# Optimization experiments

Hardware: AMD Instinct MI355X
Metric: run time of the kernel (lower is better)

Reference implementation:

```python
"""One inference step of a hybrid diffusion / flow-matching backbone (2 trunk layers).

Each layer is a single pre-RMSNorm, adaLN-modulated mixer sub-layer whose mixing width
(D_MIX = 2048) is split into two parallel head groups reading the same normalised input:
  * group A (1024 wide): grouped-query attention, 8 query heads / 4 kv heads of dim 128,
    per-head RMS-normalised q/k, 2-D axial rotary on latent tokens (row = t // GRID_W,
    col = t % GRID_W), bidirectional, swept in 128-query blocks;
  * group B (1024 wide): bidirectional Hyena order-2 gated long convolution (3 projections
    through a centred width-3 depthwise conv, implicit per-channel filters from an FFN over
    sinusoidal position features times an exponential-decay window, one forward and one
    backward filter combined into a centred filter, applied via rfft/irfft of length 2L).
One combined input projection produces q|k|v|gate_att|hyena(x0,x1,v)|gate_hy; each branch
is multiplied by SiLU of its own gate path (Mamba-style widening), the two branches are
concatenated and passed through one output projection; residual add scaled by the adaLN gate.
Context tokens (prefix of the same trunk) are modulated by c_ctx and read only context;
latent tokens are modulated by c and attend in one softmax to latent keys + cached context keys;
the Hyena branch treats context and latent as separate sequences.

Inputs:
  x_prompt (BATCH, SEQ, D_MODEL)          context tokens of new requests
  x_sample (DEC_BATCH, DEC_SEQ, D_MODEL)  noisy latent tokens (grid width GRID_W)
  cache_k  (DEC_BATCH, DEPTH, PAST_LEN, N_KV_HEADS, HEAD_DIM)  cached context keys (normed, no rotary)
  cache_v  (DEC_BATCH, DEPTH, PAST_LEN, N_KV_HEADS, HEAD_DIM)  cached context values
  c (DEC_BATCH, D_MODEL) conditioning vectors; c_ctx (D_MODEL,) learned context modulation vector
  followed by the per-layer weights (stacked over DEPTH) and the final norm gain.
Outputs (tuple):
  y_prompt (BATCH, SEQ, D_MODEL)
  y_sample (DEC_BATCH, DEC_SEQ, D_MODEL)
  new_k    (BATCH, DEPTH, SEQ, N_KV_HEADS, HEAD_DIM)
  new_v    (BATCH, DEPTH, SEQ, N_KV_HEADS, HEAD_DIM)
"""
import math
import jax, jax.numpy as jnp
from jax import lax

D_MODEL = 2048
BATCH = 16
SEQ = 256
DEPTH = 2
DEC_BATCH = 2
DEC_SEQ = 1024
PAST_LEN = 512

GRID_W = 64
D_ATT = 1024
D_HY = 1024
D_MIX = D_ATT + D_HY
HEAD_DIM = 128
N_HEADS = D_ATT // HEAD_DIM
N_KV_HEADS = 4
GROUP = N_HEADS // N_KV_HEADS
D_KV = N_KV_HEADS * HEAD_DIM
Q_BLOCK = 128
ROPE_THETA = 10000.0
ROPE_PAIRS_AXIS = HEAD_DIM // 4
SHORT_CONV = 3
POS_BANDS = 16
POS_EMB = 1 + 2 * POS_BANDS
FILT_HID = 64
DECAY_TARGET = 1e-2
FAST_DECAY_PCT = 0.3
SLOW_DECAY_PCT = 1.5
DECAY_SHIFT = 0.05
EPS = 1e-6
SPLIT_Q = D_ATT
SPLIT_K = SPLIT_Q + D_KV
SPLIT_V = SPLIT_K + D_KV
SPLIT_GA = SPLIT_V + D_ATT
SPLIT_HY = SPLIT_GA + 3 * D_HY
D_IN = SPLIT_HY + D_HY


def rmsnorm(x, g):
    x32 = x.astype(jnp.float32)
    y = x32 * lax.rsqrt(jnp.mean(x32 * x32, axis=-1, keepdims=True) + EPS)
    return (y * g.astype(jnp.float32)).astype(x.dtype)


def rope_tables(n_tokens):
    rows = n_tokens // GRID_W
    t = jnp.arange(rows * GRID_W)
    row = (t // GRID_W).astype(jnp.float32)
    col = (t % GRID_W).astype(jnp.float32)
    inv_freq = ROPE_THETA ** (-jnp.arange(ROPE_PAIRS_AXIS, dtype=jnp.float32) / ROPE_PAIRS_AXIS)
    ang = jnp.concatenate([row[:, None] * inv_freq, col[:, None] * inv_freq], axis=-1)
    return jnp.cos(ang), jnp.sin(ang)


def apply_rope(x, cos, sin):
    xr = x.reshape(x.shape[:-1] + (HEAD_DIM // 2, 2))
    x0, x1 = xr[..., 0], xr[..., 1]
    c = cos[None, :, None, :].astype(x.dtype)
    s = sin[None, :, None, :].astype(x.dtype)
    out = jnp.stack([x0 * c - x1 * s, x0 * s + x1 * c], axis=-1)
    return out.reshape(x.shape)


def attend(q, k, v):
    B, Lq = q.shape[0], q.shape[1]
    nb = Lq // Q_BLOCK
    scale = 1.0 / math.sqrt(HEAD_DIM)
    qb = q.reshape(B, nb, Q_BLOCK, N_KV_HEADS, GROUP, HEAD_DIM).transpose(1, 0, 2, 3, 4, 5)

    def one_block(qblk):
        s = jnp.einsum('bqkgd,bskd->bkgqs', qblk, k).astype(jnp.float32) * scale
        p = jax.nn.softmax(s, axis=-1).astype(v.dtype)
        return jnp.einsum('bkgqs,bskd->bqkgd', p, v)

    o = lax.map(one_block, qb)
    return o.transpose(1, 0, 2, 3, 4, 5).reshape(B, Lq, D_ATT)


def short_conv(u, w, b):
    up = jnp.pad(u, ((0, 0), (1, 1), (0, 0)))
    return w[0] * up[:, :-2] + w[1] * up[:, 1:-1] + w[2] * up[:, 2:] + b


def implicit_filter(L, f_w1, f_b1, f_w2, f_b2, f_w3, f_freq):
    f32 = jnp.float32
    tpos = jnp.arange(L, dtype=f32)
    t_norm = tpos / max(L - 1, 1)
    w = 2.0 * math.pi * tpos / L
    bands = jnp.linspace(1e-4, POS_BANDS - 1, POS_BANDS, dtype=f32)
    z = jnp.concatenate([t_norm[:, None], jnp.cos(w[:, None] * bands), -jnp.sin(w[:, None] * bands)], axis=-1)
    freq = f_freq.astype(f32)
    hdn = jnp.sin(freq * (z @ f_w1.astype(f32) + f_b1.astype(f32)))
    hdn = jnp.sin(freq * (hdn @ f_w2.astype(f32) + f_b2.astype(f32)))
    h = hdn @ f_w3.astype(f32)
    max_decay = math.log(DECAY_TARGET) / FAST_DECAY_PCT
    min_decay = math.log(DECAY_TARGET) / SLOW_DECAY_PCT
    deltas = jnp.abs(jnp.linspace(min_decay, max_decay, D_HY, dtype=f32))
    deltas = jnp.concatenate([deltas, deltas])
    h = h * (jnp.exp(-t_norm[:, None] * deltas) + DECAY_SHIFT)
    h_f, h_b = h[:, :D_HY], h[:, D_HY:]
    return jnp.concatenate([h_f[:1] + h_b[:1], h_f[1:], jnp.zeros((1, D_HY), f32), h_b[1:][::-1]], axis=0)


def hyena(u_in, conv_w, conv_b, f_w1, f_b1, f_w2, f_b2, f_w3, f_freq, hy_bias):
    L = u_in.shape[1]
    u = short_conv(u_in, conv_w, conv_b)
    x0, x1, vv = jnp.split(u, 3, axis=-1)
    z = vv * x1
    filt = implicit_filter(L, f_w1, f_b1, f_w2, f_b2, f_w3, f_freq)
    zf = jnp.fft.rfft(z.astype(jnp.float32), n=2 * L, axis=1)
    hf = jnp.fft.rfft(filt, axis=0)
    y = jnp.fft.irfft(zf * hf[None], n=2 * L, axis=1)[:, :L]
    y = y.astype(z.dtype) + hy_bias * z
    return x0 * y


def mixer_layer(x, mod, rope, ctx_kv, norm_g, w_in, q_g, k_g, conv_w, conv_b,
                f_w1, f_b1, f_w2, f_b2, f_w3, f_freq, hy_bias, w_out):
    B, L, _ = x.shape
    shift, scale, gate = jnp.split(mod, 3, axis=-1)
    h = rmsnorm(x, norm_g) * (1.0 + scale) + shift
    proj = h @ w_in
    q, k, v, g_att, hy_in, g_hy = jnp.split(proj, [SPLIT_Q, SPLIT_K, SPLIT_V, SPLIT_GA, SPLIT_HY], axis=-1)
    q = rmsnorm(q.reshape(B, L, N_HEADS, HEAD_DIM), q_g)
    k = rmsnorm(k.reshape(B, L, N_KV_HEADS, HEAD_DIM), k_g)
    v = v.reshape(B, L, N_KV_HEADS, HEAD_DIM)
    if rope is None:
        kv_out = (k, v)
        k_all, v_all = k, v
    else:
        cos, sin = rope
        q = apply_rope(q, cos, sin)
        k = apply_rope(k, cos, sin)
        k_all = jnp.concatenate([k, ctx_kv[0]], axis=1)
        v_all = jnp.concatenate([v, ctx_kv[1]], axis=1)
        kv_out = None
    att = attend(q, k_all, v_all) * jax.nn.silu(g_att)
    hy = hyena(hy_in, conv_w, conv_b, f_w1, f_b1, f_w2, f_b2, f_w3, f_freq, hy_bias) * jax.nn.silu(g_hy)
    out = jnp.concatenate([att, hy], axis=-1) @ w_out
    return x + gate * out, kv_out


def setup_inputs(seed: int = 0) -> dict:
    key = jax.random.key(seed)
    ks = jax.random.split(key, 26)

    def nrm(k, shape, s):
        return jax.random.normal(k, shape, jnp.float32) * s

    return {
        "x_prompt": nrm(ks[0], (BATCH, SEQ, D_MODEL), 1.0),
        "x_sample": nrm(ks[1], (DEC_BATCH, DEC_SEQ, D_MODEL), 1.0),
        "cache_k": nrm(ks[2], (DEC_BATCH, DEPTH, PAST_LEN, N_KV_HEADS, HEAD_DIM), 1.0),
        "cache_v": nrm(ks[3], (DEC_BATCH, DEPTH, PAST_LEN, N_KV_HEADS, HEAD_DIM), 1.0),
        "c": nrm(ks[4], (DEC_BATCH, D_MODEL), 1.0),
        "c_ctx": nrm(ks[5], (D_MODEL,), 1.0),
        "norm_g": 1.0 + nrm(ks[6], (DEPTH, D_MODEL), 0.1),
        "w_ada": nrm(ks[7], (DEPTH, D_MODEL, 3 * D_MODEL), 0.02),
        "b_ada": nrm(ks[8], (DEPTH, 3 * D_MODEL), 0.01),
        "w_in": nrm(ks[9], (DEPTH, D_MODEL, D_IN), D_MODEL ** -0.5),
        "q_norm_g": 1.0 + nrm(ks[10], (DEPTH, HEAD_DIM), 0.1),
        "k_norm_g": 1.0 + nrm(ks[11], (DEPTH, HEAD_DIM), 0.1),
        "conv_w": nrm(ks[12], (DEPTH, SHORT_CONV, 3 * D_HY), 0.5),
        "conv_b": nrm(ks[13], (DEPTH, 3 * D_HY), 0.02),
        "filt_w1": nrm(ks[14], (DEPTH, POS_EMB, FILT_HID), POS_EMB ** -0.5),
        "filt_b1": nrm(ks[15], (DEPTH, FILT_HID), 0.02),
        "filt_w2": nrm(ks[16], (DEPTH, FILT_HID, FILT_HID), FILT_HID ** -0.5),
        "filt_b2": nrm(ks[17], (DEPTH, FILT_HID), 0.02),
        "filt_w3": nrm(ks[18], (DEPTH, FILT_HID, 2 * D_HY), 0.02),
        "filt_freq": 1.0 + nrm(ks[19], (DEPTH, FILT_HID), 0.1),
        "hy_bias": nrm(ks[20], (DEPTH, D_HY), 0.1),
        "w_out": nrm(ks[21], (DEPTH, D_MIX, D_MODEL), D_MIX ** -0.5),
        "final_norm_g": 1.0 + nrm(ks[22], (D_MODEL,), 0.1),
    }


def reference(x_prompt, x_sample, cache_k, cache_v, c, c_ctx, norm_g, w_ada, b_ada, w_in,
              q_norm_g, k_norm_g, conv_w, conv_b, filt_w1, filt_b1, filt_w2, filt_b2,
              filt_w3, filt_freq, hy_bias, w_out, final_norm_g):
    rope = rope_tables(x_sample.shape[1])
    ctx = x_prompt
    lat = x_sample
    ks_out = []
    vs_out = []
    for l in range(DEPTH):
        lw = (norm_g[l], w_in[l], q_norm_g[l], k_norm_g[l], conv_w[l], conv_b[l],
              filt_w1[l], filt_b1[l], filt_w2[l], filt_b2[l], filt_w3[l], filt_freq[l],
              hy_bias[l], w_out[l])
        mod_ctx = (jax.nn.silu(c_ctx) @ w_ada[l] + b_ada[l])[None, None, :]
        mod_lat = (jax.nn.silu(c) @ w_ada[l] + b_ada[l])[:, None, :]
        ctx, kv = mixer_layer(ctx, mod_ctx, None, None, *lw)
        ks_out.append(kv[0])
        vs_out.append(kv[1])
        lat, _ = mixer_layer(lat, mod_lat, rope, (cache_k[:, l], cache_v[:, l]), *lw)
    y_prompt = rmsnorm(ctx, final_norm_g)
    y_sample = rmsnorm(lat, final_norm_g)
    new_k = jnp.stack(ks_out, axis=1)
    new_v = jnp.stack(vs_out, axis=1)
    return (y_prompt, y_sample, new_k, new_v)
```

## Files before the change

kernel.hip:

```cpp
#include <hip/hip_runtime.h>
#include <hip/hip_cooperative_groups.h>
#include <cstdio>
#include <cstdint>
namespace cg = cooperative_groups;

#define LAS __attribute__((address_space(3)))
typedef unsigned short bf16_t;
typedef short bf16x8 __attribute__((ext_vector_type(8)));
typedef float f32x4 __attribute__((ext_vector_type(4)));
typedef float f32x2 __attribute__((ext_vector_type(2)));
typedef unsigned u32x4 __attribute__((ext_vector_type(4)));
typedef unsigned u32x2 __attribute__((ext_vector_type(2)));

constexpr int DM = 2048, NCTX = 4096, NLAT = 2048, NTOK = 6144, DIN = 7168;
constexpr int CS = 256, LS = 1024, PAST = 512, KVL = LS + PAST;
constexpr int HD = 128, NKV = 4, DHY = 1024, DKV = 512;
constexpr int OFF_K = 1024, OFF_V = 1536, OFF_GA = 2048, OFF_HY = 3072, OFF_GH = 6144;
constexpr float EPS = 1e-6f;
constexpr size_t OUT_NK = (size_t)NTOK * DM, OUT_NV = OUT_NK + (size_t)16 * 2 * CS * DKV;
constexpr int NW = 8, NT = NW * 64;
#define DUP_P0 0
#define DUP_PA 0
#define DUP_PB 0
#define DUP_PC 0
#define DUP_PD 0
#define DUP_ATT 0
#define DUP_HY 0
#define DUP_SYNC 0
constexpr int MODP = 8;

constexpr size_t al256(size_t x) { return (x + 255) / 256 * 256; }
constexpr size_t WS_WIN = 0;
constexpr size_t WS_WOUT = WS_WIN + (size_t)2 * DIN * DM * 2;
constexpr size_t WS_HM = WS_WOUT + (size_t)2 * DM * DM * 2;
constexpr size_t WS_P = WS_HM + (size_t)NTOK * DM * 2;
constexpr size_t WS_KL = WS_P + (size_t)NTOK * DIN * 2;
constexpr size_t WS_VL = WS_KL + (size_t)2 * 2 * KVL * DKV * 2;
constexpr size_t WS_XB = WS_VL + (size_t)2 * 2 * KVL * DKV * 2;
constexpr size_t WS_MODP = WS_XB + (size_t)NTOK * DM * 4;
constexpr size_t WS_MODF = WS_MODP + (size_t)2 * MODP * 3 * 3 * DM * 4;
constexpr size_t WS_T = WS_MODF + (size_t)2 * 3 * 3 * DM * 4;
constexpr size_t T_LAYER = (size_t)DHY * (512 + 2048);
constexpr size_t WS_ROPE = WS_T + 2 * T_LAYER * 2;
constexpr size_t WS_BAR = WS_ROPE + (size_t)LS * 64 * 2 * 4;
constexpr size_t WS_END = WS_BAR + 16384;

constexpr int RING_BYTES = 131072, XCH_OFF = RING_BYTES, MISC_OFF = XCH_OFF + 8192, LDS_BYTES = 147456;

struct Params {
    const float* in[23];
    float* out;
    unsigned char* ws;
};

__device__ __forceinline__ unsigned f2bf(float f) { unsigned u = __builtin_bit_cast(unsigned, f); return (u + 0x7fffu + ((u >> 16) & 1u)) >> 16; }
__device__ __forceinline__ unsigned pk2(float lo, float hi) { return f2bf(lo) | (f2bf(hi) << 16); }
__device__ __forceinline__ float bf2f(unsigned short v) { return __builtin_bit_cast(float, (unsigned)v << 16); }
__device__ __forceinline__ float bflo(unsigned v) { return __builtin_bit_cast(float, v << 16); }
__device__ __forceinline__ float bfhi(unsigned v) { return __builtin_bit_cast(float, v & 0xffff0000u); }
__device__ __forceinline__ float silu_f(float x) { return x * __builtin_amdgcn_rcpf(1.f + __expf(-x)); }
__device__ __forceinline__ unsigned cvt_pk(float lo, float hi) { unsigned r; asm volatile("v_cvt_pk_bf16_f32 %0, %1, %2" : "=v"(r) : "v"(lo), "v"(hi)); return r; }
__device__ __forceinline__ float shx(float v, int m, int lane) { return __builtin_bit_cast(float, __builtin_amdgcn_ds_bpermute((lane ^ m) << 2, __builtin_bit_cast(int, v))); }
__device__ __forceinline__ float wave_sum(float v, int lane) {
#pragma unroll
    for (int o = 1; o < 64; o <<= 1) v += shx(v, o, lane);
    return v;
}
#define LDS_WAIT() asm volatile("s_waitcnt lgkmcnt(0)" ::: "memory")

namespace pg8 {
constexpr int BM = 256, BK = 64, HALF = 128, HTB = HALF * BK * 2, STAGE_BYTES = 8 * HTB, NXCD = 8, WGM = 8;
__host__ __device__ __forceinline__ int lds_byte(int r, int c) { const int st = (r >> 4) * 2 + (c >> 5), rr = r & 15, cc = c & 31, ob = rr * 64 + cc * 2; return st * 1024 + (ob ^ (((ob >> 9) & 1) << 5)); }
__host__ __device__ __forceinline__ void stage_rc(int b, int& R, int& C) { const int st = b / 1024, sb = b % 1024, swz = sb ^ (((sb >> 9) & 1) << 5); R = (st >> 1) * 16 + swz / 64; C = (st & 1) * 32 + (swz % 64) / 2; }
__host__ __device__ __forceinline__ int perm32(int rho) { const int n = rho >> 4, i = rho & 15; return 8 * (i >> 2) + 4 * n + (i & 3); }
struct Unit { int pm, pn; };
struct Gemm { const bf16_t* A; const bf16_t* Bt; int M, N, K; };
struct StaticOrder {
    int nM, nN, nwg, G, c;
    __device__ void init(int M, int N, int G_, int c_) { nM = M / BM; nN = N / BM; nwg = nM * nN; G = G_; c = c_; }
    __device__ bool next(int i, Unit& u) const {
        const long L = (long)i * G + c; if (L >= nwg) return false;
        int wgid = (int)L; { const int q = nwg / NXCD, r = nwg % NXCD, xcd = wgid % NXCD, off = wgid / NXCD; wgid = (xcd < r ? xcd * (q + 1) : r * (q + 1) + (xcd - r) * q) + off; }
        const int nig = WGM * nN, gid = wgid / nig, fm = gid * WGM, gsz = (nM - fm) < WGM ? (nM - fm) : WGM;
        u.pm = fm + ((wgid % nig) % gsz); u.pn = (wgid % nig) / gsz; return true;
    }
};
template <class Epi, class Sched>
__device__ __forceinline__ void gemm_phase(LAS unsigned char* lds, const Gemm g, const Sched& S, const Epi& E) {
    int tid = threadIdx.x; asm volatile("" : "+v"(tid));
    const int wid = __builtin_amdgcn_readfirstlane(tid >> 6), lane = tid & 63, wr = wid >> 2, wc = wid & 3, fr = lane & 15, fq = lane >> 4;
    const int K = g.K, nt = K / BK;
    unsigned voffA[2], voffB[2];
#pragma unroll
    for (int i = 0; i < 2; ++i) { int R, C; stage_rc(tid * 16 + i * 8192, R, C); const int Rb = Epi::PERM ? ((R & ~31) + perm32(R & 31)) : R;
        voffA[i] = (unsigned)(R * K + C) * 2u; voffB[i] = (unsigned)(Rb * K + C) * 2u; }
    const size_t kstep = (size_t)(BK * 2);
    const size_t hstep = (size_t)HALF * K * 2;
    const size_t tstep = 2 * hstep;
    const unsigned ldsw = (unsigned)wid * 1024u;
    const int aoff = lds_byte(wr * 64 + fr, fq * 8), boff = lds_byte(wc * 32 + fr, fq * 8);
#define PG8_SA(b, h) (((b) * 2 + (h)) * HTB)
#define PG8_SB(b, h) ((4 + (b) * 2 + (h)) * HTB)
#define PG8_STAGE(bufoff, gbase, voff) do { _Pragma("unroll") for (int _i = 0; _i < 2; ++_i) \
        __builtin_amdgcn_global_load_lds((const unsigned*)((const char*)(gbase) + (voff)[_i]), (LAS unsigned*)(lds + (bufoff) + ldsw + _i * 8192), 16, 0, 0); } while (0)
#define PG8_LDA(dst, b, h) do { _Pragma("unroll") for (int m = 0; m < 4; ++m) _Pragma("unroll") for (int k = 0; k < 2; ++k) dst[m][k] = *(const LAS bf16x8*)(lds + PG8_SA(b, h) + aoff + m * 2048 + k * 1024); } while (0)
#define PG8_LDB(dst, b, h) do { _Pragma("unroll") for (int n = 0; n < 2; ++n) _Pragma("unroll") for (int k = 0; k < 2; ++k) dst[n][k] = *(const LAS bf16x8*)(lds + PG8_SB(b, h) + boff + n * 2048 + k * 1024); } while (0)
#define PG8_MMA(ai, bj, At, Bt) do { __builtin_amdgcn_s_setprio(1); _Pragma("unroll") for (int m = 0; m < 4; ++m) _Pragma("unroll") for (int n = 0; n < 2; ++n) _Pragma("unroll") for (int k = 0; k < 2; ++k) \
        acc[ai][bj][m][n] = __builtin_amdgcn_mfma_f32_16x16x32_bf16(Bt[n][k], At[m][k], acc[ai][bj][m][n], 0, 0, 0); __builtin_amdgcn_s_setprio(0); } while (0)
#define PG8_WAIT_V(n) asm volatile("s_waitcnt vmcnt(" #n ")" ::: "memory")
#define PG8_WAIT_L(n) asm volatile("s_waitcnt lgkmcnt(" #n ")" ::: "memory")
#define PG8_BAR __builtin_amdgcn_s_barrier()
#define PG8_SCHED __builtin_amdgcn_sched_barrier(0)
    Unit cur, nxt; int ui = 0;
    if (!S.next(0, cur)) return;
    f32x4 acc[2][2][4][2];
#pragma unroll
    for (int a = 0; a < 2; ++a)
#pragma unroll
        for (int b = 0; b < 2; ++b)
#pragma unroll
            for (int m = 0; m < 4; ++m)
#pragma unroll
                for (int n = 0; n < 2; ++n) acc[a][b][m][n] = (f32x4){0.f, 0.f, 0.f, 0.f};
    bf16x8 At[4][2], B0[2][2], B1[2][2];
    const char* cA = (const char*)g.A + (size_t)cur.pm * tstep; const char* cB = (const char*)g.Bt + (size_t)cur.pn * tstep;
    PG8_STAGE(PG8_SB(0, 0), cB, voffB); PG8_STAGE(PG8_SB(0, 1), cB + hstep, voffB); PG8_STAGE(PG8_SA(0, 0), cA, voffA); PG8_STAGE(PG8_SA(0, 1), cA + hstep, voffA);
    if (wr == 1) PG8_BAR;
    PG8_WAIT_V(2); PG8_BAR;
    PG8_STAGE(PG8_SB(1, 0), cB + kstep, voffB); PG8_STAGE(PG8_SA(1, 0), cA + kstep, voffA); PG8_STAGE(PG8_SB(1, 1), cB + hstep + kstep, voffB);
    PG8_WAIT_V(6); PG8_BAR;
    for (;;) {
        const bool has_next = S.next(ui + 1, nxt);
        const char* nA = has_next ? (const char*)g.A + (size_t)nxt.pm * tstep : cA; const char* nB = has_next ? (const char*)g.Bt + (size_t)nxt.pn * tstep : cB;
        for (int t = 0; t < nt; t += 2) {
            const bool last = (t == nt - 2);
            const char* a1 = cA + (size_t)(t + 1) * kstep;
            const char* a2 = last ? nA : cA + (size_t)(t + 2) * kstep; const char* b2 = last ? nB : cB + (size_t)(t + 2) * kstep;
            const char* a3 = a2 + kstep; const char* b3 = b2 + kstep;
            PG8_LDB(B0, 0, 0); PG8_LDB(B1, 0, 1); PG8_SCHED; PG8_LDA(At, 0, 0); PG8_STAGE(PG8_SA(1, 1), a1 + hstep, voffA);
            PG8_WAIT_V(8); PG8_WAIT_L(0); PG8_BAR; PG8_MMA(0, 0, At, B0); PG8_MMA(0, 1, At, B1); PG8_BAR; PG8_SCHED;
            PG8_LDA(At, 0, 1); PG8_STAGE(PG8_SB(0, 0), b2, voffB); PG8_STAGE(PG8_SB(0, 1), b2 + hstep, voffB); PG8_STAGE(PG8_SA(0, 0), a2, voffA);
            PG8_WAIT_V(8); PG8_WAIT_L(0); PG8_BAR; PG8_MMA(1, 0, At, B0); PG8_MMA(1, 1, At, B1); PG8_BAR; PG8_SCHED;
            PG8_LDB(B0, 1, 0); PG8_LDB(B1, 1, 1); PG8_SCHED; PG8_LDA(At, 1, 0); PG8_STAGE(PG8_SA(0, 1), a2 + hstep, voffA);
            PG8_WAIT_V(8); PG8_WAIT_L(0); PG8_BAR; PG8_MMA(0, 0, At, B0); PG8_MMA(0, 1, At, B1); PG8_BAR; PG8_SCHED;
            PG8_LDA(At, 1, 1); PG8_STAGE(PG8_SB(1, 0), b3, voffB); PG8_STAGE(PG8_SB(1, 1), b3 + hstep, voffB); PG8_STAGE(PG8_SA(1, 0), a3, voffA);
            PG8_WAIT_V(8); PG8_WAIT_L(0); PG8_BAR; PG8_MMA(1, 0, At, B0); PG8_MMA(1, 1, At, B1); PG8_BAR; PG8_SCHED;
        }
        if (wr == 0) PG8_BAR;
        E(acc, cur, wr, wc, fr, fq);
        if (!has_next) break;
#pragma unroll
        for (int a = 0; a < 2; ++a)
#pragma unroll
            for (int b = 0; b < 2; ++b)
#pragma unroll
                for (int m = 0; m < 4; ++m)
#pragma unroll
                    for (int n = 0; n < 2; ++n) acc[a][b][m][n] = (f32x4){0.f, 0.f, 0.f, 0.f};
        cur = nxt; cA = nA; cB = nB; ++ui;
        if (wr == 1) PG8_BAR;
    }
    PG8_WAIT_V(0);
    PG8_BAR;
#undef PG8_SA
#undef PG8_SB
#undef PG8_STAGE
#undef PG8_LDA
#undef PG8_LDB
#undef PG8_MMA
#undef PG8_WAIT_V
#undef PG8_WAIT_L
#undef PG8_BAR
#undef PG8_SCHED
}
}

struct EpiInProj {
    static constexpr bool PERM = true;
    bf16_t* P; bf16_t* KLl; bf16_t* VLl;
    float* out; const float* qg; const float* kg; const float* rope; LAS float* xch; int layer;
    __device__ __forceinline__ void operator()(f32x4 (&acc)[2][2][4][2], const pg8::Unit& u, int wr, int wc, int fr, int fq) const {
        const int pn = u.pn, pm = u.pm;
        const bool lat = pm >= 16;
        asm volatile("" : "+v"(fr), "+v"(fq));
        const int rl0 = wr * 64 + fr, cl0 = wc * 32 + 8 * fq;
        if (pn < 6) {
#pragma unroll
            for (int ai = 0; ai < 2; ++ai)
#pragma unroll
                for (int m = 0; m < 4; ++m)
#pragma unroll
                    for (int bj = 0; bj < 2; ++bj) {
                        const f32x4 a = acc[ai][bj][m][0], b = acc[ai][bj][m][1];
                        float s = (a[0] * a[0] + a[1] * a[1]) + (a[2] * a[2] + a[3] * a[3]) + (b[0] * b[0] + b[1] * b[1]) + (b[2] * b[2] + b[3] * b[3]);
                        s += shx(s, 16, fq * 16 + fr); s += shx(s, 32, fq * 16 + fr);
                        if (fq == 0) xch[((ai * 128 + rl0 + m * 16) * 2 + bj) * 4 + wc] = s;
                    }
            LDS_WAIT(); __builtin_amdgcn_s_barrier(); asm volatile("" ::: "memory");
            const float* gsrc = (pn < 4) ? qg : kg;
            const f32x4 g0 = *(const f32x4*)(gsrc + cl0), g1 = *(const f32x4*)(gsrc + cl0 + 4);
#pragma unroll
            for (int ai = 0; ai < 2; ++ai)
#pragma unroll
                for (int m = 0; m < 4; ++m) {
                    const int rl = ai * 128 + rl0 + m * 16, row = pm * 256 + rl;
#pragma unroll
                    for (int bj = 0; bj < 2; ++bj) {
                        const f32x4 pp = *(const LAS f32x4*)(xch + (rl * 2 + bj) * 4);
                        const float rs = rsqrtf(((pp[0] + pp[1]) + (pp[2] + pp[3])) * (1.f / HD) + EPS);
                        f32x4 v0 = acc[ai][bj][m][0] * rs * g0, v1 = acc[ai][bj][m][1] * rs * g1;
                        if (lat) {
                            const int t = (row - NCTX) & (LS - 1);
                            const f32x4 c0 = *(const f32x4*)(rope + ((size_t)t * 64 + (cl0 >> 1)) * 2), c1 = *(const f32x4*)(rope + ((size_t)t * 64 + (cl0 >> 1) + 2) * 2);
                            f32x4 w0, w1;
                            w0[0] = v0[0] * c0[0] - v0[1] * c0[1]; w0[1] = v0[0] * c0[1] + v0[1] * c0[0]; w0[2] = v0[2] * c0[2] - v0[3] * c0[3]; w0[3] = v0[2] * c0[3] + v0[3] * c0[2];
                            w1[0] = v1[0] * c1[0] - v1[1] * c1[1]; w1[1] = v1[0] * c1[1] + v1[1] * c1[0]; w1[2] = v1[2] * c1[2] - v1[3] * c1[3]; w1[3] = v1[2] * c1[3] + v1[3] * c1[2];
                            v0 = w0; v1 = w1;
                        }
                        u32x4 w; w.x = cvt_pk(v0[0], v0[1]); w.y = cvt_pk(v0[2], v0[3]); w.z = cvt_pk(v1[0], v1[1]); w.w = cvt_pk(v1[2], v1[3]);
                        const int col = pn * 256 + bj * 128 + cl0;
                        if (pn < 4 || !lat) *(u32x4*)(P + (size_t)row * DIN + col) = w;
                        if (pn >= 4) {
                            const int kc = col - OFF_K;
                            if (!lat) { float* o = out + OUT_NK + ((size_t)(pm * 2 + layer) * CS + rl) * DKV + kc; *(f32x4*)o = v0; *(f32x4*)(o + 4) = v1; }
                            else { const int b = (pm - 16) >> 2, t = ((pm - 16) & 3) * 256 + rl; *(u32x4*)(KLl + ((size_t)b * KVL + t) * DKV + kc) = w; }
                        }
                    }
                    asm volatile("" ::: "memory");
                }
        } else {
            const bool is_v = pn < 8, act = (pn >= 8 && pn < 12) || pn >= 24;
#pragma unroll
            for (int ai = 0; ai < 2; ++ai)
#pragma unroll
                for (int m = 0; m < 4; ++m) {
                    const int rl = ai * 128 + rl0 + m * 16, row = pm * 256 + rl;
#pragma unroll
                    for (int bj = 0; bj < 2; ++bj) {
                        f32x4 v0 = acc[ai][bj][m][0], v1 = acc[ai][bj][m][1];
                        if (act) {
#pragma unroll
                            for (int e = 0; e < 4; ++e) { v0[e] = silu_f(v0[e]); v1[e] = silu_f(v1[e]); }
                        }
                        u32x4 w; w.x = cvt_pk(v0[0], v0[1]); w.y = cvt_pk(v0[2], v0[3]); w.z = cvt_pk(v1[0], v1[1]); w.w = cvt_pk(v1[2], v1[3]);
                        const int col = pn * 256 + bj * 128 + cl0;
                        if (!is_v || !lat) *(u32x4*)(P + (size_t)row * DIN + col) = w;
                        if (is_v) {
                            const int vc = col - OFF_V;
                            if (!lat) { float* o = out + OUT_NV + ((size_t)(pm * 2 + layer) * CS + rl) * DKV + vc; *(f32x4*)o = v0; *(f32x4*)(o + 4) = v1; }
                            else { const int b = (pm - 16) >> 2, t = ((pm - 16) & 3) * 256 + rl; *(u32x4*)(VLl + ((size_t)b * KVL + t) * DKV + vc) = w; }
                        }
                    }
                    asm volatile("" ::: "memory");
                }
        }
    }
};
struct EpiOutProj {
    static constexpr bool PERM = true;
    const float* xc; const float* xl; float* xo; const float* modf;
    __device__ __forceinline__ void operator()(f32x4 (&acc)[2][2][4][2], const pg8::Unit& u, int wr, int wc, int fr, int fq) const {
        const int pn = u.pn, pm = u.pm;
        const bool lat = pm >= 16;
        const int j = lat ? 1 + ((pm - 16) >> 2) : 0;
        const float* gate = modf + (size_t)j * 3 * DM + 2 * DM;
        const float* xin = lat ? xl - (size_t)NCTX * DM : xc;
        asm volatile("" : "+v"(fr), "+v"(fq));
        const int rl0 = wr * 64 + fr, cl0 = wc * 32 + 8 * fq;
#pragma unroll
        for (int bj = 0; bj < 2; ++bj) {
            const int col = pn * 256 + bj * 128 + cl0;
            const f32x4 g0 = *(const f32x4*)(gate + col), g1 = *(const f32x4*)(gate + col + 4);
#pragma unroll
            for (int ai = 0; ai < 2; ++ai)
#pragma unroll
                for (int m = 0; m < 4; ++m) {
                    const size_t off = (size_t)(pm * 256 + ai * 128 + rl0 + m * 16) * DM + col;
                    const f32x4 x0 = *(const f32x4*)(xin + off), x1 = *(const f32x4*)(xin + off + 4);
                    *(f32x4*)(xo + off) = x0 + g0 * acc[ai][bj][m][0]; *(f32x4*)(xo + off + 4) = x1 + g1 * acc[ai][bj][m][1];
                }
        }
    }
};

__device__ __forceinline__ void p0_transpose_item(const float* W, int K, int N, bf16_t* WT, LAS float* scr, int item, int lane) {
    const int nblk = N / 32, kb = item / nblk, nb = item % nblk, k0 = 64 * kb, n0 = 32 * nb;
#pragma unroll 8
    for (int i = 0; i < 32; ++i) { const int kk = 2 * i + (lane >> 5); scr[kk * 33 + (lane & 31)] = W[(size_t)(k0 + kk) * N + n0 + (lane & 31)]; }
    LDS_WAIT();
    const int c = lane & 7;
#pragma unroll
    for (int j = 0; j < 4; ++j) { const int n = (lane >> 3) + 8 * j; const LAS float* s = scr + (8 * c) * 33 + n;
        u32x4 o; o.x = pk2(s[0 * 33], s[1 * 33]); o.y = pk2(s[2 * 33], s[3 * 33]); o.z = pk2(s[4 * 33], s[5 * 33]); o.w = pk2(s[6 * 33], s[7 * 33]);
        *(u32x4*)(WT + (size_t)(n0 + n) * K + k0 + 8 * c) = o; }
    LDS_WAIT();
}

template <int DIR>
__device__ __forceinline__ void filter_item(const Params& p, int l, int L, int ci, bf16_t* T, LAS float* scr) {
    int tid = threadIdx.x; asm volatile("" : "+v"(tid));
    const float* w1 = p.in[14] + l * 33 * 64; const float* b1 = p.in[15] + l * 64; const float* w2 = p.in[16] + l * 64 * 64; const float* b2 = p.in[17] + l * 64;
    const float* w3 = p.in[18] + (size_t)l * 64 * 2048; const float* freq = p.in[19] + l * 64;
    LAS float* zf = scr;
    LAS float* h1 = scr + 32 * 33;
    LAS float* h2t = h1 + 32 * 64;
    const int tbase = DIR == 0 ? 1 + 32 * ci : 32 * ci;
    for (int idx = tid; idx < 32 * 33; idx += NT) {
        const int tt = idx / 33, f = idx % 33; const float t = (float)(tbase + tt);
        const float t_norm = t / (float)(L - 1), w = 2.0f * 3.14159265358979323846f * t / (float)L;
        float v;
        if (f == 0) v = t_norm;
        else { const int i = (f - 1) & 15; const float band = 1e-4f + (float)i * ((15.f - 1e-4f) / 15.f); v = f <= 16 ? cosf(w * band) : -sinf(w * band); }
        zf[idx] = v;
    }
    __syncthreads();
    for (int idx = tid; idx < 32 * 64; idx += NT) {
        const int tt = idx >> 6, j = idx & 63; float a = b1[j];
        for (int f = 0; f < 33; ++f) a += zf[tt * 33 + f] * w1[f * 64 + j];
        h1[idx] = sinf(freq[j] * a);
    }
    __syncthreads();
    for (int idx = tid; idx < 32 * 64; idx += NT) {
        const int tt = idx >> 6, j = idx & 63; float a = b2[j];
        for (int i = 0; i < 64; ++i) a += h1[tt * 64 + i] * w2[i * 64 + j];
        h2t[j * 32 + tt] = sinf(freq[j] * a);
    }
    __syncthreads();
    const int c = tid * 2;
    float acc0[32], acc1[32];
#pragma unroll
    for (int tt = 0; tt < 32; ++tt) { acc0[tt] = 0.f; acc1[tt] = 0.f; }
    float e0 = 0.f, e1 = 0.f;
    const bool extra = (DIR == 1 && ci == 0);
    for (int j = 0; j < 64; ++j) {
        const f32x2 wv = *(const f32x2*)(w3 + (size_t)j * 2048 + DIR * 1024 + c);
#pragma unroll
        for (int q = 0; q < 8; ++q) {
            const f32x4 hv = *(const LAS f32x4*)(h2t + j * 32 + q * 4);
#pragma unroll
            for (int e = 0; e < 4; ++e) { acc0[q * 4 + e] += hv[e] * wv[0]; acc1[q * 4 + e] += hv[e] * wv[1]; }
        }
        if (extra) { const f32x2 wf = *(const f32x2*)(w3 + (size_t)j * 2048 + c); const float h0 = h2t[j * 32]; e0 += h0 * wf[0]; e1 += h0 * wf[1]; }
    }
    const float max_decay = logf(1e-2f) / 0.3f, min_decay = logf(1e-2f) / 1.5f;
    const float d0 = fabsf(min_decay + (float)c * ((max_decay - min_decay) / 1023.f)), d1 = fabsf(min_decay + (float)(c + 1) * ((max_decay - min_decay) / 1023.f));
#pragma unroll
    for (int tt = 0; tt < 32; ++tt) {
        const int t = tbase + tt; const float t_norm = (float)t / (float)(L - 1);
        float v0 = acc0[tt] * (__expf(-t_norm * d0) + 0.05f), v1 = acc1[tt] * (__expf(-t_norm * d1) + 0.05f);
        if (DIR == 0 && t >= L) { v0 = 0.f; v1 = 0.f; }
        if (extra && tt == 0) { v0 += e0 * 1.05f + p.in[20][l * DHY + c]; v1 += e1 * 1.05f + p.in[20][l * DHY + c + 1]; }
        acc0[tt] = v0; acc1[tt] = v1;
    }
    const int n0 = DIR == 0 ? L - 32 - 32 * ci : L + 32 * ci;
    bf16_t* r0 = T + (size_t)c * (2 * L) + n0; bf16_t* r1 = r0 + 2 * L;
#pragma unroll
    for (int q = 0; q < 4; ++q) {
        u32x4 a, b;
        if (DIR == 0) {
            a.x = pk2(acc0[31 - (8 * q + 0)], acc0[31 - (8 * q + 1)]); a.y = pk2(acc0[31 - (8 * q + 2)], acc0[31 - (8 * q + 3)]); a.z = pk2(acc0[31 - (8 * q + 4)], acc0[31 - (8 * q + 5)]); a.w = pk2(acc0[31 - (8 * q + 6)], acc0[31 - (8 * q + 7)]);
            b.x = pk2(acc1[31 - (8 * q + 0)], acc1[31 - (8 * q + 1)]); b.y = pk2(acc1[31 - (8 * q + 2)], acc1[31 - (8 * q + 3)]); b.z = pk2(acc1[31 - (8 * q + 4)], acc1[31 - (8 * q + 5)]); b.w = pk2(acc1[31 - (8 * q + 6)], acc1[31 - (8 * q + 7)]);
        } else {
            a.x = pk2(acc0[8 * q + 0], acc0[8 * q + 1]); a.y = pk2(acc0[8 * q + 2], acc0[8 * q + 3]); a.z = pk2(acc0[8 * q + 4], acc0[8 * q + 5]); a.w = pk2(acc0[8 * q + 6], acc0[8 * q + 7]);
            b.x = pk2(acc1[8 * q + 0], acc1[8 * q + 1]); b.y = pk2(acc1[8 * q + 2], acc1[8 * q + 3]); b.z = pk2(acc1[8 * q + 4], acc1[8 * q + 5]); b.w = pk2(acc1[8 * q + 6], acc1[8 * q + 7]);
        }
        *(u32x4*)(r0 + 8 * q) = a; *(u32x4*)(r1 + 8 * q) = b;
    }
    __syncthreads();
}

namespace att {
using s16x4 = __attribute__((ext_vector_type(4))) short;
using f32x16 = __attribute__((ext_vector_type(16))) float;
constexpr int D = 128, QBLK = 32, KVBLK = 64;
constexpr float SCALE = 0.088388347648318440f, THR = 8.f;
constexpr size_t SHM_V = KVBLK * D * 2, SHM_K = KVBLK * D * 2, SHM_ATTN = 2 * SHM_V + 2 * SHM_K + NW * 64 * 4;
#define KSWZ(row, colB) ((row) * 256 + ((colB) ^ (((row) & 7) << 4)))
#define SBAR() __builtin_amdgcn_sched_barrier(0)
__device__ __forceinline__ int crow(int r, int hi) { return (r & 3) + 8 * (r >> 2) + 4 * hi; }
__device__ __forceinline__ void partialSM(f32x16& p0, f32x16& p1, float& m_reg, float& mn, float& alpha) {
  constexpr float C = SCALE * 1.4426950408889634f;
  float pmax = p0[0];
#pragma unroll
  for (int r = 1; r < 16; ++r) pmax = fmaxf(pmax, p0[r]);
#pragma unroll
  for (int r = 0; r < 16; ++r) pmax = fmaxf(pmax, p1[r]);
  { auto rr = __builtin_amdgcn_permlane32_swap(__float_as_uint(pmax), __float_as_uint(pmax), false, false);
    pmax = fmaxf(__uint_as_float(rr[0]), __uint_as_float(rr[1])); }
  if (__builtin_expect(__all(pmax - m_reg <= THR / SCALE), 1)) { mn = m_reg; alpha = 1.f; }
  else { mn = fmaxf(m_reg, pmax); alpha = __builtin_amdgcn_exp2f((m_reg - mn) * C); m_reg = mn; }
  float mnC = -mn * C;
#pragma unroll
  for (int r = 0; r < 16; ++r) p0[r] = fmaf(p0[r], C, mnC);
#pragma unroll
  for (int r = 0; r < 16; ++r) p1[r] = fmaf(p1[r], C, mnC);
#pragma unroll
  for (int r = 0; r < 16; ++r) p0[r] = __builtin_amdgcn_exp2f(p0[r]);
}
__device__ __forceinline__ void finishSM(f32x16& p0, f32x16& p1, float alpha, float& l_reg, bf16x8& pa0, bf16x8& pa1, bf16x8& pa2, bf16x8& pa3) {
#pragma unroll
  for (int r = 0; r < 16; ++r) p1[r] = __builtin_amdgcn_exp2f(p1[r]);
  float ps = 0;
#pragma unroll
  for (int r = 0; r < 16; ++r) ps += p0[r];
#pragma unroll
  for (int r = 0; r < 16; ++r) ps += p1[r];
  { auto rr = __builtin_amdgcn_permlane32_swap(__float_as_uint(ps), __float_as_uint(ps), false, false);
    ps = __uint_as_float(rr[0]) + __uint_as_float(rr[1]); }
  l_reg = l_reg * alpha + ps;
#define PK4(P, BASE, OUT) do { unsigned a0 = cvt_pk(P[BASE + 0], P[BASE + 1]), a1 = cvt_pk(P[BASE + 2], P[BASE + 3]);   \
    unsigned b0 = cvt_pk(P[BASE + 4], P[BASE + 5]), b1 = cvt_pk(P[BASE + 6], P[BASE + 7]);                              \
    auto r0 = __builtin_amdgcn_permlane32_swap(a0, b0, false, false); auto r1 = __builtin_amdgcn_permlane32_swap(a1, b1, false, false); \
    u32x4 w = {r0[0], r1[0], r0[1], r1[1]}; OUT = *reinterpret_cast<bf16x8*>(&w); } while (0)
  PK4(p0, 0, pa0); PK4(p0, 8, pa1); PK4(p1, 0, pa2); PK4(p1, 8, pa3);
#undef PK4
}
__device__ __forceinline__ void qkt(f32x16& p0, f32x16& p1, const bf16_t* Ks, const bf16x8* qr, int r32, int hi) {
  p0 = f32x16{}; p1 = f32x16{};
#pragma unroll
  for (int d0 = 0; d0 < 8; ++d0) { int cb = (d0 * 16 + hi * 8) * 2;
    bf16x8 b0 = *reinterpret_cast<const bf16x8*>((const char*)Ks + KSWZ(r32, cb));
    bf16x8 b1 = *reinterpret_cast<const bf16x8*>((const char*)Ks + KSWZ(32 + r32, cb));
    p0 = __builtin_amdgcn_mfma_f32_32x32x16_bf16(b0, qr[d0], p0, 0, 0, 0);
    p1 = __builtin_amdgcn_mfma_f32_32x32x16_bf16(b1, qr[d0], p1, 0, 0, 0); }
}
__device__ __forceinline__ int v_st(int k, int c) { const int kk = (k & ~0xC) | ((k & 4) << 1) | ((k & 8) >> 1); return ((kk >> 3) * 4 + (c >> 5)) * 512 + ((kk & 7) * 32 + (c & 31)) * 2; }
__device__ __forceinline__ int v_rd_base(int lane) { return ((lane & 3) << 3) | (((lane >> 2) & 3) << 6) | (((lane >> 4) & 1) << 5) | (((lane >> 5) & 1) << 8); }
constexpr int v_rd_off(int d0, int ks, int half) { return d0 * 512 + ks * 4096 + half * 2048; }
template <int OFF> __device__ __forceinline__ s16x4 tr_read(int vb) {
  s16x4 r; asm volatile("ds_read_b64_tr_b16 %0, %1 offset:%2" : "=&v"(r) : "v"(vb), "i"(OFF) : "memory"); return r;
}
template <int D0> __device__ __forceinline__ void pv_one(f32x16& od, int vb, bf16x8 pa0, bf16x8 pa1, bf16x8 pa2, bf16x8 pa3) {
  const s16x4 l0 = tr_read<v_rd_off(D0, 0, 0)>(vb), h0 = tr_read<v_rd_off(D0, 0, 1)>(vb), l1 = tr_read<v_rd_off(D0, 1, 0)>(vb), h1 = tr_read<v_rd_off(D0, 1, 1)>(vb);
  const s16x4 l2 = tr_read<v_rd_off(D0, 2, 0)>(vb), h2 = tr_read<v_rd_off(D0, 2, 1)>(vb), l3 = tr_read<v_rd_off(D0, 3, 0)>(vb), h3 = tr_read<v_rd_off(D0, 3, 1)>(vb);
  asm volatile("s_waitcnt lgkmcnt(0)" ::: "memory"); SBAR();
#define PK(L, H) (bf16x8){L[0], L[1], L[2], L[3], H[0], H[1], H[2], H[3]}
  od = __builtin_amdgcn_mfma_f32_32x32x16_bf16(pa0, PK(l0, h0), od, 0, 0, 0);
  od = __builtin_amdgcn_mfma_f32_32x32x16_bf16(pa1, PK(l1, h1), od, 0, 0, 0);
  od = __builtin_amdgcn_mfma_f32_32x32x16_bf16(pa2, PK(l2, h2), od, 0, 0, 0);
  od = __builtin_amdgcn_mfma_f32_32x32x16_bf16(pa3, PK(l3, h3), od, 0, 0, 0);
#undef PK
}
__device__ __forceinline__ void pv_d0(f32x16* o, int vb, bf16x8 pa0, bf16x8 pa1, bf16x8 pa2, bf16x8 pa3) {
  pv_one<0>(o[0], vb, pa0, pa1, pa2, pa3); pv_one<1>(o[1], vb, pa0, pa1, pa2, pa3); pv_one<2>(o[2], vb, pa0, pa1, pa2, pa3); pv_one<3>(o[3], vb, pa0, pa1, pa2, pa3);
}
__device__ __forceinline__ void attn_body(const bf16_t* __restrict__ Qb, int ldq, const bf16_t* __restrict__ Kh, const bf16_t* __restrict__ Vh, int ldk,
                                          const bf16_t* __restrict__ Gb, int ldg, bf16_t* __restrict__ Ob, int ldo, int seq, char* lds) {
  int tid = threadIdx.x; asm volatile("" : "+v"(tid));
  const int wid = tid >> 6, lane = tid & 63, r32 = lane & 31, hi = lane >> 5;
  bf16_t* V_lds = (bf16_t*)lds; bf16_t* K_lds = (bf16_t*)(lds + 2 * SHM_V);
  float* wsf = (float*)(lds + 2 * SHM_V + 2 * SHM_K) + wid * 64; float* li_l = wsf; float* al_l = wsf + 32;
  float m_reg = -1e30f, l_reg = 0; f32x16 o[4] = {}; bf16x8 qr[8];
  const bf16_t* Qw = Qb + (long)(wid * QBLK + r32) * ldq + hi * 8;
#pragma unroll
  for (int d0 = 0; d0 < 8; ++d0) qr[d0] = *reinterpret_cast<const bf16x8*>(Qw + d0 * 16);
  const int sr = tid >> 4, sc = (tid & 15) * 8, vst0 = v_st(sr, sc), vst1 = v_st(32 + sr, sc);
  const int vb0 = (int)(uintptr_t)V_lds + v_rd_base(lane);
  struct { bf16x8 vs0, vs1, ks0, ks1; } sr_[2];
  const unsigned kvoff0 = (unsigned)(sr * ldk + sc) * 2u, kvoff1 = kvoff0 + (unsigned)(64 * ldk);
#define SLOAD(i, k0) do { const char* vb_ = (const char*)Vh + (size_t)(k0) * ldk * 2; const char* kb_ = (const char*)Kh + (size_t)(k0) * ldk * 2; \
    sr_[i].vs0 = *reinterpret_cast<const bf16x8*>(vb_ + kvoff0); sr_[i].vs1 = *reinterpret_cast<const bf16x8*>(vb_ + kvoff1); \
    sr_[i].ks0 = *reinterpret_cast<const bf16x8*>(kb_ + kvoff0); sr_[i].ks1 = *reinterpret_cast<const bf16x8*>(kb_ + kvoff1); } while (0)
#define SWRITE(b, i) do { *(bf16x8*)((char*)V_lds + (b) * SHM_V + vst0) = sr_[i].vs0;          \
    *(bf16x8*)((char*)V_lds + (b) * SHM_V + vst1) = sr_[i].vs1; int kc = sc * 2;               \
    *(bf16x8*)((char*)K_lds + (b) * SHM_K + KSWZ(sr, kc)) = sr_[i].ks0;                       \
    *(bf16x8*)((char*)K_lds + (b) * SHM_K + KSWZ(32 + sr, kc)) = sr_[i].ks1; } while (0)
#define SWAIT() asm volatile("s_waitcnt vmcnt(4)" ::: "memory")
#define RESC(a) do { if (__any((a) < 1.f)) { if (hi == 0) al_l[r32] = (a); asm volatile("s_waitcnt lgkmcnt(0)" ::: "memory"); \
    _Pragma("unroll") for (int d = 0; d < 4; ++d) _Pragma("unroll") for (int r = 0; r < 16; ++r) o[d][r] *= al_l[crow(r, hi)]; } } while (0)
  f32x16 pA0, pA1, pB0, pB1; float mnA, mnB, alA, alB; bf16x8 pa0, pa1, pa2, pa3; const int NTL = seq / KVBLK;
  constexpr int SE = 0, SO = 1;
  SLOAD(SE, 0); asm volatile("s_waitcnt vmcnt(0)" ::: "memory"); SWRITE(0, SE); __syncthreads();
  qkt(pA0, pA1, K_lds, qr, r32, hi); partialSM(pA0, pA1, m_reg, mnA, alA);
  SLOAD(SO, KVBLK); if (2 < NTL) SLOAD(SE, 2 * KVBLK);
  SWAIT(); SWRITE(1, SO); __syncthreads();
  for (int j = 1; j + 1 < NTL; j += 2) {
    SBAR(); qkt(pB0, pB1, (bf16_t*)((char*)K_lds + SHM_K), qr, r32, hi);
    finishSM(pA0, pA1, alA, l_reg, pa0, pa1, pa2, pa3); SBAR();
    SLOAD(SO, (j + 2) * KVBLK); SBAR();
    pv_d0(o, vb0, pa0, pa1, pa2, pa3); partialSM(pB0, pB1, m_reg, mnB, alB);
    __syncthreads(); SWAIT(); SWRITE(0, SE);
    RESC(alB); __syncthreads();
    SBAR(); qkt(pA0, pA1, K_lds, qr, r32, hi);
    finishSM(pB0, pB1, alB, l_reg, pa0, pa1, pa2, pa3); SBAR();
    if (j + 3 < NTL) SLOAD(SE, (j + 3) * KVBLK); SBAR();
    pv_d0(o, vb0 + (int)SHM_V, pa0, pa1, pa2, pa3); partialSM(pA0, pA1, m_reg, mnA, alA);
    __syncthreads(); SWAIT(); SWRITE(1, SO);
    RESC(alA); __syncthreads();
  }
  SBAR(); qkt(pB0, pB1, (bf16_t*)((char*)K_lds + SHM_K), qr, r32, hi);
  finishSM(pA0, pA1, alA, l_reg, pa0, pa1, pa2, pa3); SBAR();
  pv_d0(o, vb0, pa0, pa1, pa2, pa3); partialSM(pB0, pB1, m_reg, mnB, alB);
  __syncthreads(); RESC(alB);
  finishSM(pB0, pB1, alB, l_reg, pa0, pa1, pa2, pa3); SBAR();
  pv_d0(o, vb0 + (int)SHM_V, pa0, pa1, pa2, pa3);
  if (hi == 0) li_l[r32] = l_reg; asm volatile("s_waitcnt lgkmcnt(0)" ::: "memory");
  float rli[16];
#pragma unroll
  for (int r = 0; r < 16; ++r) rli[r] = __builtin_amdgcn_rcpf(li_l[crow(r, hi)]);
  bf16_t* Ow = Ob + (long)(wid * QBLK) * ldo; const bf16_t* Gw = Gb + (long)(wid * QBLK) * ldg;
#pragma unroll
  for (int r = 0; r < 16; ++r) { const int orow = crow(r, hi);
#pragma unroll
    for (int d0 = 0; d0 < 4; ++d0) Ow[(long)orow * ldo + d0 * 32 + r32] = (bf16_t)f2bf(o[d0][r] * rli[r] * bf2f(Gw[(long)orow * ldg + d0 * 32 + r32])); }
  __syncthreads();
#undef SLOAD
#undef SWRITE
#undef SWAIT
#undef RESC
}
#undef KSWZ
#undef SBAR
}

namespace hy {
using f32x16 = __attribute__((ext_vector_type(16))) float;
constexpr int Z_OFF = 0, T_OFF = 65536, TW = 8448, ZERO_OFF = T_OFF + 8 * TW;
template <int L>
__device__ __forceinline__ void unit(const Params& p, int layer, int base, int cg, LAS unsigned char* lds, const bf16_t* P, bf16_t* HM, const bf16_t* Tl) {
    constexpr int NB = L / 32, NP = L / 256, C1OFF = 4 * L + 68;
    int tid = threadIdx.x; asm volatile("" : "+v"(tid));
    const int lane = tid & 63, wave = __builtin_amdgcn_readfirstlane(tid >> 6);
    const float* cw = p.in[12] + (size_t)layer * 3 * 3072; const float* cb = p.in[13] + layer * 3072;
    {
        const int q = tid >> 2, oct = tid & 3, n = q >> 2, c = q & 3, T0 = n * 32 + c * 8, ch0 = cg * 32 + oct * 8;
        if (tid < 16) *(LAS unsigned*)(lds + ZERO_OFF + tid * 4) = 0u;
        const bf16_t* src = P + (size_t)(base + T0) * DIN + OFF_HY + ch0;
        const bool has_prev = (T0 & (L - 1)) != 0, has_next = ((T0 + 8) & (L - 1)) != 0;
        u32x4 r1[10], r2[10];
#pragma unroll
        for (int j = 0; j < 10; ++j) {
            const bool ok = (j == 0) ? has_prev : (j == 9 ? has_next : true);
            if (ok) { r1[j] = *(const u32x4*)(src + (long)(j - 1) * DIN + DHY); r2[j] = *(const u32x4*)(src + (long)(j - 1) * DIN + 2 * DHY); }
            else { r1[j] = (u32x4){0u, 0u, 0u, 0u}; r2[j] = (u32x4){0u, 0u, 0u, 0u}; }
        }
#pragma unroll
        for (int cc = 0; cc < 8; ++cc) {
            const int ch = ch0 + cc;
            const float w10 = cw[DHY + ch], w11 = cw[3072 + DHY + ch], w12 = cw[2 * 3072 + DHY + ch], b1 = cb[DHY + ch];
            const float w20 = cw[2 * DHY + ch], w21 = cw[3072 + 2 * DHY + ch], w22 = cw[2 * 3072 + 2 * DHY + ch], b2 = cb[2 * DHY + ch];
            float x1[10], x2[10];
#pragma unroll
            for (int j = 0; j < 10; ++j) { const unsigned a = r1[j][cc >> 1], b = r2[j][cc >> 1]; x1[j] = (cc & 1) ? bfhi(a) : bflo(a); x2[j] = (cc & 1) ? bfhi(b) : bflo(b); }
            float z[8];
#pragma unroll
            for (int e = 0; e < 8; ++e) { const float u1 = b1 + w10 * x1[e] + w11 * x1[e + 1] + w12 * x1[e + 2], u2 = b2 + w20 * x2[e] + w21 * x2[e + 1] + w22 * x2[e + 2]; z[e] = u1 * u2; }
            u32x4 w; w.x = cvt_pk(z[0], z[1]); w.y = cvt_pk(z[2], z[3]); w.z = cvt_pk(z[4], z[5]); w.w = cvt_pk(z[6], z[7]);
            *(LAS u32x4*)(lds + Z_OFF + (oct * 8 + cc) * 2048 + n * 64 + ((c ^ ((n >> 2) & 3)) << 4)) = w;
        }
    }
    __syncthreads();
    {
        LAS unsigned char* tw = lds + T_OFF + wave * TW;
        const int r = lane & 31, h = lane >> 5, e = r & 1;
        for (int ci = 0; ci < 4; ++ci) {
            const int chl = wave * 4 + ci, ch = cg * 32 + chl;
            const unsigned char* Tsrc = (const unsigned char*)(Tl + (size_t)ch * (2 * L));
            u32x4 d[NP];
#pragma unroll
            for (int i = 0; i < NP; ++i) d[i] = *(const u32x4*)(Tsrc + i * 1024 + lane * 16);
#pragma unroll
            for (int i = 0; i < NP; ++i) {
                *(LAS u32x4*)(tw + i * 1024 + lane * 16) = d[i];
                unsigned nx = (unsigned)__builtin_amdgcn_ds_bpermute(((lane + 1) & 63) << 2, (int)d[i].x);
                const unsigned nfirst = (i + 1 < NP) ? (unsigned)__builtin_amdgcn_readlane((int)d[(i + 1 < NP) ? i + 1 : i].x, 0) : 0u;
                if (lane == 63) nx = nfirst;
                LAS unsigned* o = (LAS unsigned*)(tw + C1OFF + i * 1024 + lane * 16);
                o[0] = __builtin_amdgcn_alignbit(d[i].y, d[i].x, 16); o[1] = __builtin_amdgcn_alignbit(d[i].z, d[i].y, 16);
                o[2] = __builtin_amdgcn_alignbit(d[i].w, d[i].z, 16); o[3] = __builtin_amdgcn_alignbit(nx, d[i].w, 16);
            }
            LDS_WAIT(); __builtin_amdgcn_wave_barrier();
            const LAS unsigned char* aBase = tw + e * C1OFF + ((((L - r - e) >> 1) + 4 * h) << 2);
            const LAS unsigned char* zc = lds + Z_OFF + chl * 2048;
            f32x16 acc0 = {}, acc1 = {};
#pragma unroll 3
            for (int k = -(NB - 1); k <= NB - 1; ++k) {
                const int np = r - k;
                const bool valid = (L == 1024) ? ((unsigned)np < 32u) : ((unsigned)((r & 7) - k) < 8u);
                const int c0 = h ^ ((np >> 2) & 3);
                const LAS unsigned char* zp = zc + np * 64;
                const LAS unsigned char* z0 = valid ? zp + (c0 << 4) : lds + ZERO_OFF;
                const LAS unsigned char* z1 = valid ? zp + ((c0 ^ 2) << 4) : lds + ZERO_OFF;
                const LAS unsigned* ap = (const LAS unsigned*)(aBase - 64 * k);
                const u32x4 a0 = {ap[0], ap[1], ap[2], ap[3]}, a1 = {ap[8], ap[9], ap[10], ap[11]};
                const bf16x8 b0 = *(const LAS bf16x8*)z0, b1 = *(const LAS bf16x8*)z1;
                acc0 = __builtin_amdgcn_mfma_f32_32x32x16_bf16(__builtin_bit_cast(bf16x8, a0), b0, acc0, 0, 0, 0);
                acc1 = __builtin_amdgcn_mfma_f32_32x32x16_bf16(__builtin_bit_cast(bf16x8, a1), b1, acc1, 0, 0, 0);
            }
#pragma unroll
            for (int q = 0; q < 4; ++q) {
                u32x2 w; w.x = cvt_pk(acc0[4 * q] + acc1[4 * q], acc0[4 * q + 1] + acc1[4 * q + 1]); w.y = cvt_pk(acc0[4 * q + 2] + acc1[4 * q + 2], acc0[4 * q + 3] + acc1[4 * q + 3]);
                *(LAS u32x2*)(lds + Z_OFF + chl * 2048 + r * 64 + ((q ^ ((r >> 2) & 3)) << 4) + h * 8) = w;
            }
            LDS_WAIT(); __builtin_amdgcn_wave_barrier();
        }
    }
    __syncthreads();
    {
        const int oct = tid & 3, ch0 = cg * 32 + oct * 8;
        f32x4 w0[2], w1[2], w2[2], bb[2];
#pragma unroll
        for (int i = 0; i < 2; ++i) { w0[i] = *(const f32x4*)(cw + ch0 + 4 * i); w1[i] = *(const f32x4*)(cw + 3072 + ch0 + 4 * i); w2[i] = *(const f32x4*)(cw + 2 * 3072 + ch0 + 4 * i); bb[i] = *(const f32x4*)(cb + ch0 + 4 * i); }
#pragma unroll 2
        for (int it = 0; it < 8; ++it) {
            const int T = (tid >> 2) + 128 * it, n = T >> 5, i = T & 31;
            const bf16_t* src = P + (size_t)(base + T) * DIN + OFF_HY + ch0;
            const bool has_prev = (T & (L - 1)) != 0, has_next = ((T + 1) & (L - 1)) != 0;
            const u32x4 xc = *(const u32x4*)src;
            u32x4 xp = {0u, 0u, 0u, 0u}, xn = {0u, 0u, 0u, 0u};
            if (has_prev) xp = *(const u32x4*)(src - DIN);
            if (has_next) xn = *(const u32x4*)(src + DIN);
            const u32x4 gh = *(const u32x4*)(P + (size_t)(base + T) * DIN + OFF_GH + ch0);
            const LAS unsigned char* yb = lds + Z_OFF + (oct * 8) * 2048 + n * 64 + (((i >> 3) ^ ((n >> 2) & 3)) << 4) + (i & 7) * 2;
            float o[8];
#pragma unroll
            for (int cc = 0; cc < 8; ++cc) {
                const unsigned a = xp[cc >> 1], b = xc[cc >> 1], c2 = xn[cc >> 1], g = gh[cc >> 1];
                const float fp = (cc & 1) ? bfhi(a) : bflo(a), fc = (cc & 1) ? bfhi(b) : bflo(b), fn = (cc & 1) ? bfhi(c2) : bflo(c2), fg = (cc & 1) ? bfhi(g) : bflo(g);
                const float x0 = bb[cc >> 2][cc & 3] + w0[cc >> 2][cc & 3] * fp + w1[cc >> 2][cc & 3] * fc + w2[cc >> 2][cc & 3] * fn;
                const float y = bf2f(*(const LAS unsigned short*)(yb + cc * 2048));
                o[cc] = x0 * y * fg;
            }
            u32x4 w; w.x = cvt_pk(o[0], o[1]); w.y = cvt_pk(o[2], o[3]); w.z = cvt_pk(o[4], o[5]); w.w = cvt_pk(o[6], o[7]);
            *(u32x4*)(HM + (size_t)(base + T) * DM + DHY + ch0) = w;
        }
    }
    __syncthreads();
}
}

#define XB_TMO      128
#define XB_XCNT(j)  (256  + 64 * (j))
#define XB_XSUB(j)  (1280 + 64 * (j))
#define XB_XGEN(j)  (2304 + 64 * (j))
#define XB_TOP      3328
#define XB_TOPGEN   3392
#define XCD_BAR_WORDS 3456
#define XB_SPIN_CAP (1u << 18)
__device__ __forceinline__ unsigned xb_ld(unsigned* p)              { return __hip_atomic_load(p, __ATOMIC_RELAXED, __HIP_MEMORY_SCOPE_AGENT); }
__device__ __forceinline__ unsigned xb_add(unsigned* p, unsigned v) { return __hip_atomic_fetch_add(p, v, __ATOMIC_RELAXED, __HIP_MEMORY_SCOPE_AGENT); }
__device__ __forceinline__ unsigned xb_xcc_id() { return (unsigned)__builtin_amdgcn_s_getreg((3 << 11) | 20) & 0xFu; }
#define XB_SPIN(cond, bar) do { unsigned _sp = 0; while (cond) { __builtin_amdgcn_s_sleep(1); \
    if ((++_sp & 255u) == 0u) { if (xb_ld(&(bar)[XB_TMO])) break; if (_sp > XB_SPIN_CAP) { atomicAdd(&(bar)[XB_TMO], 1u); break; } } } } while (0)
struct XcdBarrier { unsigned* bar; unsigned x; volatile LAS unsigned* st; };
__device__ __forceinline__ XcdBarrier xcd_barrier_post(unsigned* bar, volatile LAS unsigned* st) {
    XcdBarrier b; b.bar = bar; b.x = xb_xcc_id(); b.st = st;
    if (threadIdx.x == 0) (void)xb_add(&bar[XB_XCNT(b.x)], 1u);
    return b;
}
__device__ __forceinline__ void xcd_barrier_complete(unsigned* bar, unsigned x, unsigned& nloc, unsigned& nx) {
    const unsigned G = gridDim.x * gridDim.y * gridDim.z;
    unsigned sum, cnt, mine, sp = 0u;
    for (;;) {
        sum = 0u; cnt = 0u; mine = 0u;
#pragma unroll
        for (unsigned j = 0; j < 16; ++j) { const unsigned c = xb_ld(&bar[XB_XCNT(j)]); sum += c; cnt += (c > 0u) ? 1u : 0u; mine = (j == x) ? c : mine; }
        if (sum == G) break;
        __builtin_amdgcn_s_sleep(1);
        if ((++sp & 255u) == 0u) { if (xb_ld(&bar[XB_TMO])) break; if (sp > XB_SPIN_CAP) { atomicAdd(&bar[XB_TMO], 1u); break; } }
    }
    nloc = mine > 0u ? mine : 1u; nx = cnt > 0u ? cnt : 1u;
}
__device__ __forceinline__ void xcd_barrier(const XcdBarrier& b) {
    asm volatile("s_waitcnt vmcnt(0)" ::: "memory");
    __syncthreads();
    int t0_ = threadIdx.x; asm volatile("" : "+v"(t0_));
    if (t0_ == 0) {
        unsigned* bar = b.bar;
        __builtin_amdgcn_s_waitcnt(0);
        unsigned nloc = b.st[0], nx = b.st[1];
        if (nloc == 0u) { xcd_barrier_complete(bar, b.x, nloc, nx); b.st[0] = nloc; b.st[1] = nx; }
        const unsigned old = xb_add(&bar[XB_XSUB(b.x)], 1u);
        const unsigned gen = old / nloc;
        if (old + 1u == (gen + 1u) * nloc) {
            __builtin_amdgcn_fence(__ATOMIC_RELEASE, "agent");
            asm volatile("s_waitcnt vmcnt(0)" ::: "memory");
            const unsigned og = xb_add(&bar[XB_TOP], 1u);
            const unsigned tg = og / nx;
            if (og + 1u == (tg + 1u) * nx) xb_add(&bar[XB_TOPGEN], 1u);
            else XB_SPIN(xb_ld(&bar[XB_TOPGEN]) == tg, bar);
            __builtin_amdgcn_fence(__ATOMIC_ACQUIRE, "agent");
            xb_add(&bar[XB_XGEN(b.x)], 1u);
            asm volatile("s_waitcnt vmcnt(0)" ::: "memory");
        } else {
            XB_SPIN(xb_ld(&bar[XB_XGEN(b.x)]) == gen, bar);
            __builtin_amdgcn_fence(__ATOMIC_ACQUIRE, "agent");
            asm volatile("s_waitcnt vmcnt(0)" ::: "memory");
        }
    }
    __syncthreads();
}

__global__ void __launch_bounds__(NT, 2) fwd_megakernel(Params p) {
    extern __shared__ __attribute__((aligned(16))) unsigned char lds_raw[];
    LAS unsigned char* lds = (LAS unsigned char*)lds_raw;
    if (threadIdx.x < 2) ((volatile LAS unsigned*)(lds + MISC_OFF))[threadIdx.x] = 0u;
    __syncthreads();
    (void)xcd_barrier_post((unsigned*)(p.ws + WS_BAR), (volatile LAS unsigned*)(lds + MISC_OFF));
#define GRID_SYNC() do { XcdBarrier gb_; gb_.bar = (unsigned*)(p.ws + WS_BAR); gb_.x = xb_xcc_id(); gb_.st = (volatile LAS unsigned*)(lds + MISC_OFF); xcd_barrier(gb_); } while (0)
    const int wave = __builtin_amdgcn_readfirstlane(threadIdx.x >> 6);
    const int G = gridDim.x, bx = blockIdx.x, vcu = (G % 8 == 0) ? (bx % 8) * (G / 8) + bx / 8 : bx;
    const int gw = wave * G + vcu, NGW = G * NW;
#define PHASE_IDS() int tid = threadIdx.x; asm volatile("" : "+v"(tid)); const int lane = tid & 63; (void)lane; int gwp = gw; asm volatile("" : "+s"(gwp)); (void)gwp
#define WS_PTRS() unsigned char* ws = p.ws; asm volatile("" : "+s"(ws)); \
    bf16_t* WinT = (bf16_t*)(ws + WS_WIN); bf16_t* WoutT = (bf16_t*)(ws + WS_WOUT); bf16_t* HM = (bf16_t*)(ws + WS_HM); bf16_t* P = (bf16_t*)(ws + WS_P); \
    bf16_t* KL = (bf16_t*)(ws + WS_KL); bf16_t* VL = (bf16_t*)(ws + WS_VL); float* XB = (float*)(ws + WS_XB); \
    float* modp = (float*)(ws + WS_MODP); float* modf = (float*)(ws + WS_MODF); bf16_t* Tt = (bf16_t*)(ws + WS_T); float* rope = (float*)(ws + WS_ROPE); \
    const float* x_prompt = p.in[0]; const float* x_sample = p.in[1]; \
    (void)WinT; (void)WoutT; (void)HM; (void)P; (void)KL; (void)VL; (void)XB; (void)modp; (void)modf; (void)Tt; (void)rope; (void)x_prompt; (void)x_sample

    for (int rep = 0; rep < 1 + DUP_P0; ++rep) {
        PHASE_IDS(); WS_PTRS();
        LAS float* scr = (LAS float*)(lds + wave * 8448);
        LAS float* sc = (LAS float*)(lds + 8 * 8448);
        LAS float* fscr = (LAS float*)(lds + 8 * 8448 + 3 * DM * 4);
        for (int i = tid; i < DM; i += NT) { sc[i] = silu_f(p.in[5][i]); sc[DM + i] = silu_f(p.in[4][i]); sc[2 * DM + i] = silu_f(p.in[4][DM + i]); }
        __syncthreads();
        for (int fi = vcu; fi < 160; fi += G) {
            const int l = fi / 80; int r = fi % 80; int L, dir, ci; bf16_t* T = Tt + (size_t)l * T_LAYER;
            if (r < 16) { L = 256; dir = r / 8; ci = r % 8; } else { r -= 16; L = 1024; dir = r / 32; ci = r % 32; T += (size_t)DHY * 512; }
            if (dir == 0) filter_item<0>(p, l, L, ci, T, fscr); else filter_item<1>(p, l, L, ci, T, fscr);
        }
        constexpr int I_GEMV = 2 * 24 * MODP;
        constexpr int I_WIN = (DM / 64) * (DIN / 32), I_WOUT = (DM / 64) * (DM / 32);
        constexpr int I_CACHE = 2 * 2 * 2 * PAST, I_ROPE = LS;
        constexpr int I_TOTAL = I_GEMV + 2 * I_WIN + 2 * I_WOUT + I_CACHE + I_ROPE;
        for (int it = gwp; it < I_TOTAL; it += NGW) {
            int r = it;
            if (r < I_GEMV) {
                const int kc = r % MODP, nc = (r / MODP) % 24, l = r / (MODP * 24);
                const float* w = p.in[7] + ((size_t)l * DM + kc * 256) * (3 * DM) + nc * 256 + lane * 4;
                f32x4 a0 = {0.f, 0.f, 0.f, 0.f}, a1 = a0, a2 = a0;
#pragma unroll 8
                for (int k = 0; k < 256; ++k) {
                    const f32x4 wv = *(const f32x4*)(w + (size_t)k * (3 * DM));
                    const int kk = kc * 256 + k;
                    a0 += wv * sc[kk]; a1 += wv * sc[DM + kk]; a2 += wv * sc[2 * DM + kk];
                }
                float* o = modp + ((size_t)(l * MODP + kc) * 3) * (3 * DM) + nc * 256 + lane * 4;
                *(f32x4*)o = a0; *(f32x4*)(o + 3 * DM) = a1; *(f32x4*)(o + 2 * 3 * DM) = a2;
                continue;
            }
            r -= I_GEMV;
            if (r < 2 * I_WIN) { const int l = r / I_WIN; p0_transpose_item(p.in[9] + (size_t)l * DM * DIN, DM, DIN, WinT + (size_t)l * DIN * DM, scr, r % I_WIN, lane); continue; }
            r -= 2 * I_WIN;
            if (r < 2 * I_WOUT) { const int l = r / I_WOUT; p0_transpose_item(p.in[21] + (size_t)l * DM * DM, DM, DM, WoutT + (size_t)l * DM * DM, scr, r % I_WOUT, lane); continue; }
            r -= 2 * I_WOUT;
            if (r < I_CACHE) {
                const int s = r % PAST, l = (r / PAST) & 1, b = (r / (2 * PAST)) & 1, which = r / (4 * PAST);
                const float* src = p.in[2 + which] + (((size_t)b * 2 + l) * PAST + s) * DKV + lane * 8;
                const f32x4 v0 = *(const f32x4*)src, v1 = *(const f32x4*)(src + 4);
                u32x4 w; w.x = pk2(v0[0], v0[1]); w.y = pk2(v0[2], v0[3]); w.z = pk2(v1[0], v1[1]); w.w = pk2(v1[2], v1[3]);
                bf16_t* dst = (which ? VL : KL) + (((size_t)l * 2 + b) * KVL + LS + s) * DKV + lane * 8;
                *(u32x4*)dst = w;
                continue;
            }
            r -= I_CACHE;
            {
                const int t = r; const float rowp = (float)(t / 64), colp = (float)(t % 64);
                const float invf = powf(10000.f, -(float)(lane & 31) / 32.f);
                const float ang = (lane < 32 ? rowp : colp) * invf;
                *(f32x2*)(rope + ((size_t)t * 64 + lane) * 2) = (f32x2){cosf(ang), sinf(ang)};
            }
        }
    GRID_SYNC();
    }

    {
        PHASE_IDS(); WS_PTRS();
        const int idx = vcu * NT + tid;
        if (idx < 2 * 3 * 3 * DM) {
            const int n = idx % (3 * DM), j = (idx / (3 * DM)) % 3, l = idx / (9 * DM); float sacc = p.in[8][l * 3 * DM + n];
#pragma unroll
            for (int q = 0; q < MODP; ++q) sacc += modp[((size_t)(l * MODP + q) * 3 + j) * (3 * DM) + n];
            modf[idx] = sacc;
        }
    }
    GRID_SYNC();

    for (int layer = 0; layer < 2; ++layer) {
        for (int rep = 0; rep < 1 + DUP_PA; ++rep) {
            PHASE_IDS(); WS_PTRS();
            const float* ng = p.in[6] + layer * DM;
            for (int row = gwp; row < NTOK; row += NGW) {
                const float* xr = layer == 0 ? (row < NCTX ? x_prompt + (size_t)row * DM : x_sample + (size_t)(row - NCTX) * DM) : XB + (size_t)row * DM;
                const int j = row < NCTX ? 0 : 1 + (row - NCTX) / LS;
                const float* mrow = modf + ((size_t)layer * 3 + j) * (3 * DM);
                f32x4 v[8]; float ss = 0.f;
#pragma unroll
                for (int i = 0; i < 8; ++i) { v[i] = *(const f32x4*)(xr + 4 * lane + 256 * i); ss += (v[i][0] * v[i][0] + v[i][1] * v[i][1]) + (v[i][2] * v[i][2] + v[i][3] * v[i][3]); }
                ss = wave_sum(ss, lane);
                const float rs = rsqrtf(ss * (1.f / DM) + EPS);
#pragma unroll
                for (int i = 0; i < 8; ++i) {
                    const int col = 4 * lane + 256 * i;
                    const f32x4 gg = *(const f32x4*)(ng + col);
                    const f32x4 sh = *(const f32x4*)(mrow + col), scl = *(const f32x4*)(mrow + DM + col);
                    const f32x4 h = v[i] * rs * gg * (scl + 1.f) + sh;
                    u32x2 w; w.x = pk2(h[0], h[1]); w.y = pk2(h[2], h[3]);
                    *(u32x2*)(HM + (size_t)row * DM + col) = w;
                }
            }
        GRID_SYNC();
        }

        for (int rep = 0; rep < 1 + DUP_PB; ++rep) {
            WS_PTRS();
            pg8::Gemm g{HM, WinT + (size_t)layer * DIN * DM, NTOK, DIN, DM};
            pg8::StaticOrder S; S.init(NTOK, DIN, G, bx);
            EpiInProj E{P, KL + (size_t)layer * 2 * KVL * DKV, VL + (size_t)layer * 2 * KVL * DKV, p.out, p.in[10] + layer * HD, p.in[11] + layer * HD, rope, (LAS float*)(lds + XCH_OFF), layer};
            pg8::gemm_phase<EpiInProj, pg8::StaticOrder>(lds, g, S, E);
        GRID_SYNC();
        }

        for (int rep = 0; rep < 1 + DUP_PC; ++rep) {
            WS_PTRS();
            const bf16_t* KLl = KL + (size_t)layer * 2 * KVL * DKV; const bf16_t* VLl = VL + (size_t)layer * 2 * KVL * DKV;
            const bf16_t* T256 = Tt + (size_t)layer * T_LAYER; const bf16_t* T1024 = T256 + (size_t)DHY * 512;
            for (int slot = bx; slot < 448; slot += G) {
                if (slot < 192) {
                    const bf16_t *Qb, *Kh, *Vh, *Gb; bf16_t* Ob; int ldk, seq;
                    if (slot < 64) { const int b = slot >> 5, h = (slot >> 2) & 7, qb = slot & 3, kv = h >> 1; const size_t tok0 = NCTX + b * LS + qb * 256;
                        Qb = P + tok0 * DIN + h * HD; Gb = P + tok0 * DIN + OFF_GA + h * HD; Ob = HM + tok0 * DM + h * HD;
                        Kh = KLl + (size_t)b * KVL * DKV + kv * HD; Vh = VLl + (size_t)b * KVL * DKV + kv * HD; ldk = DKV; seq = KVL; }
                    else { const int u = slot - 64, b = u >> 3, h = u & 7, kv = h >> 1; const size_t tok0 = (size_t)b * CS;
                        Qb = P + tok0 * DIN + h * HD; Gb = P + tok0 * DIN + OFF_GA + h * HD; Ob = HM + tok0 * DM + h * HD;
                        Kh = P + tok0 * DIN + OFF_K + kv * HD; Vh = P + tok0 * DIN + OFF_V + kv * HD; ldk = DIN; seq = CS; }
                    for (int r2 = 0; r2 < 1 + DUP_ATT; ++r2) att::attn_body(Qb, DIN, Kh, Vh, ldk, Gb, DIN, Ob, DM, seq, (char*)lds_raw);
                } else if (slot < 256) { const int u = slot - 192; for (int r2 = 0; r2 < 1 + DUP_HY; ++r2) hy::unit<1024>(p, layer, (4 + (u >> 5)) * 1024, u & 31, lds, P, HM, T1024); }
                else if (slot >= 320) { const int u = slot - 320; for (int r2 = 0; r2 < 1 + DUP_HY; ++r2) hy::unit<256>(p, layer, (u >> 5) * 1024, u & 31, lds, P, HM, T256); }
            }
        GRID_SYNC();
        }

        for (int rep = 0; rep < 1 + (layer == 0 ? DUP_PD : 0); ++rep) {
            WS_PTRS();
            pg8::Gemm g{HM, WoutT + (size_t)layer * DM * DM, NTOK, DM, DM};
            pg8::StaticOrder S; S.init(NTOK, DM, G, bx);
            EpiOutProj E{layer == 0 ? x_prompt : XB, layer == 0 ? x_sample : XB + (size_t)NCTX * DM, XB, modf + (size_t)layer * 3 * 3 * DM};
            pg8::gemm_phase<EpiOutProj, pg8::StaticOrder>(lds, g, S, E);
        GRID_SYNC();
        }
    }

    for (int r3 = 0; r3 < DUP_SYNC; ++r3) GRID_SYNC();
    {
        PHASE_IDS(); WS_PTRS();
        const float* fg = p.in[22];
        for (int row = gwp; row < NTOK; row += NGW) {
            const float* xr = XB + (size_t)row * DM;
            f32x4 v[8]; float ss = 0.f;
#pragma unroll
            for (int i = 0; i < 8; ++i) { v[i] = *(const f32x4*)(xr + 4 * lane + 256 * i); ss += (v[i][0] * v[i][0] + v[i][1] * v[i][1]) + (v[i][2] * v[i][2] + v[i][3] * v[i][3]); }
            ss = wave_sum(ss, lane);
            const float rs = rsqrtf(ss * (1.f / DM) + EPS);
#pragma unroll
            for (int i = 0; i < 8; ++i) { const int col = 4 * lane + 256 * i; *(f32x4*)(p.out + (size_t)row * DM + col) = v[i] * rs * *(const f32x4*)(fg + col); }
        }
    }
}

extern "C" void kernel_launch(void* const* d_in, const int* in_sizes, int n_in, void* d_out, int out_size, void* d_ws, size_t ws_size, hipStream_t stream) {
    static int grid = 0;
    if (grid == 0) {
        if (n_in != 23 || ws_size < WS_END) { fprintf(stderr, "kernel_launch: n_in %d ws %zu (need %zu)\n", n_in, ws_size, (size_t)WS_END); grid = -1; return; }
        int dev = 0, cus = 0, per_cu = 0;
        if (hipGetDevice(&dev) != hipSuccess || hipDeviceGetAttribute(&cus, hipDeviceAttributeMultiprocessorCount, dev) != hipSuccess) { grid = -1; return; }
        if (hipFuncSetAttribute((const void*)fwd_megakernel, hipFuncAttributeMaxDynamicSharedMemorySize, LDS_BYTES) != hipSuccess) { fprintf(stderr, "kernel_launch: hipFuncSetAttribute failed\n"); grid = -1; return; }
        if (hipOccupancyMaxActiveBlocksPerMultiprocessor(&per_cu, (const void*)fwd_megakernel, NT, LDS_BYTES) != hipSuccess || per_cu < 1) { fprintf(stderr, "kernel_launch: occupancy query says %d\n", per_cu); grid = -1; return; }
        grid = cus;
    }
    if (grid < 0) return;
    Params prm{};
    for (int i = 0; i < 23; ++i) prm.in[i] = (const float*)d_in[i];
    prm.out = (float*)d_out; prm.ws = (unsigned char*)d_ws;
    if (hipMemsetAsync((char*)d_ws + WS_BAR, 0, 16384, stream) != hipSuccess) { fprintf(stderr, "kernel_launch: memset failed\n"); return; }
    void* args[] = {&prm};
    hipError_t e = hipLaunchCooperativeKernel((const void*)fwd_megakernel, dim3(grid), dim3(NT), args, LDS_BYTES, stream);
    if (e != hipSuccess) fprintf(stderr, "cooperative launch failed: %s (grid %d)\n", hipGetErrorString(e), grid);
}
```

Before: 833.2 us.

## Split latent attention over KV halves, overlap layer-1 prep, and restructure memory loops

Latent attention units are now split into two halves of the KV sequence. Each half writes an unnormalised partial output plus running max and sum to workspace, and a new grid phase merges the halves and applies the gate. The aim is better load balance across CUs, at the cost of an extra grid sync and fp32 partial traffic. The change also moves layer-1 weight transposes and modulation prep into idle blocks during layer-0 GEMM phases. It adds several smaller tweaks: wider vectorised weight transpose, Hyena filter prefetch and batched conv loads, an LDS-staged attention epilogue, a shallower attention staging depth, multi-row final RMSNorm, and a larger MODP.

```diff
diff --git a/kernel.hip b/kernel.hip
--- a/kernel.hip
+++ b/kernel.hip
@@ -5,6 +5,7 @@
 namespace cg = cooperative_groups;
 
 #define LAS __attribute__((address_space(3)))
+#define GAS __attribute__((address_space(1)))
 typedef unsigned short bf16_t;
 typedef short bf16x8 __attribute__((ext_vector_type(8)));
 typedef float f32x4 __attribute__((ext_vector_type(4)));
@@ -27,7 +28,9 @@
 #define DUP_ATT 0
 #define DUP_HY 0
 #define DUP_SYNC 0
-constexpr int MODP = 8;
+#define DUP_EPI 0
+constexpr int MODP = 32;
+constexpr int RIF = 3;
 
 constexpr size_t al256(size_t x) { return (x + 255) / 256 * 256; }
 constexpr size_t WS_WIN = 0;
@@ -42,7 +45,9 @@
 constexpr size_t WS_T = WS_MODF + (size_t)2 * 3 * 3 * DM * 4;
 constexpr size_t T_LAYER = (size_t)DHY * (512 + 2048);
 constexpr size_t WS_ROPE = WS_T + 2 * T_LAYER * 2;
-constexpr size_t WS_BAR = WS_ROPE + (size_t)LS * 64 * 2 * 4;
+constexpr size_t WS_OPART = WS_ROPE + (size_t)LS * 64 * 2 * 4;
+constexpr size_t WS_ML = WS_OPART + (size_t)64 * 2 * 256 * 128 * 4;
+constexpr size_t WS_BAR = WS_ML + (size_t)64 * 2 * 256 * 2 * 4;
 constexpr size_t WS_END = WS_BAR + 16384;
 
 constexpr int RING_BYTES = 131072, XCH_OFF = RING_BYTES, MISC_OFF = XCH_OFF + 8192, LDS_BYTES = 147456;
@@ -147,7 +152,7 @@
             PG8_WAIT_V(8); PG8_WAIT_L(0); PG8_BAR; PG8_MMA(1, 0, At, B0); PG8_MMA(1, 1, At, B1); PG8_BAR; PG8_SCHED;
         }
         if (wr == 0) PG8_BAR;
-        E(acc, cur, wr, wc, fr, fq);
+        for (int r4 = 0; r4 < 1 + DUP_EPI; ++r4) { E(acc, cur, wr, wc, fr, fq); if (DUP_EPI) __builtin_amdgcn_s_barrier(); }
         if (!has_next) break;
 #pragma unroll
         for (int a = 0; a < 2; ++a)
@@ -284,16 +289,26 @@
 };
 
 __device__ __forceinline__ void p0_transpose_item(const float* W, int K, int N, bf16_t* WT, LAS float* scr, int item, int lane) {
-    const int nblk = N / 32, kb = item / nblk, nb = item % nblk, k0 = 64 * kb, n0 = 32 * nb;
-#pragma unroll 8
-    for (int i = 0; i < 32; ++i) { const int kk = 2 * i + (lane >> 5); scr[kk * 33 + (lane & 31)] = W[(size_t)(k0 + kk) * N + n0 + (lane & 31)]; }
-    LDS_WAIT();
+    const int nblk = N / 64, kb = item / nblk, nb = item % nblk, k0 = 64 * kb, n0 = 64 * nb;
+    const int kr = lane >> 3, c4 = (lane & 7) * 4;
+    f32x4 v[2][8];
+    const GAS float* src = (const GAS float*)W + (size_t)(k0 + kr) * N + n0 + c4;
+#pragma unroll
+    for (int h = 0; h < 2; ++h)
+#pragma unroll
+        for (int i = 0; i < 8; ++i) v[h][i] = *(const GAS f32x4*)(src + (size_t)(8 * i) * N + 32 * h);
     const int c = lane & 7;
 #pragma unroll
-    for (int j = 0; j < 4; ++j) { const int n = (lane >> 3) + 8 * j; const LAS float* s = scr + (8 * c) * 33 + n;
-        u32x4 o; o.x = pk2(s[0 * 33], s[1 * 33]); o.y = pk2(s[2 * 33], s[3 * 33]); o.z = pk2(s[4 * 33], s[5 * 33]); o.w = pk2(s[6 * 33], s[7 * 33]);
-        *(u32x4*)(WT + (size_t)(n0 + n) * K + k0 + 8 * c) = o; }
-    LDS_WAIT();
+    for (int h = 0; h < 2; ++h) {
+#pragma unroll
+        for (int i = 0; i < 8; ++i) { LAS float* d = scr + (8 * i + kr) * 33 + c4; d[0] = v[h][i][0]; d[1] = v[h][i][1]; d[2] = v[h][i][2]; d[3] = v[h][i][3]; }
+        LDS_WAIT();
+#pragma unroll
+        for (int j = 0; j < 4; ++j) { const int n = (lane >> 3) + 8 * j; const LAS float* s_ = scr + (8 * c) * 33 + n;
+            u32x4 o; o.x = cvt_pk(s_[0 * 33], s_[1 * 33]); o.y = cvt_pk(s_[2 * 33], s_[3 * 33]); o.z = cvt_pk(s_[4 * 33], s_[5 * 33]); o.w = cvt_pk(s_[6 * 33], s_[7 * 33]);
+            *(u32x4*)(WT + (size_t)(n0 + 32 * h + n) * K + k0 + 8 * c) = o; }
+        LDS_WAIT();
+    }
 }
 
 template <int DIR>
@@ -445,7 +460,7 @@
   pv_one<0>(o[0], vb, pa0, pa1, pa2, pa3); pv_one<1>(o[1], vb, pa0, pa1, pa2, pa3); pv_one<2>(o[2], vb, pa0, pa1, pa2, pa3); pv_one<3>(o[3], vb, pa0, pa1, pa2, pa3);
 }
 __device__ __forceinline__ void attn_body(const bf16_t* __restrict__ Qb, int ldq, const bf16_t* __restrict__ Kh, const bf16_t* __restrict__ Vh, int ldk,
-                                          const bf16_t* __restrict__ Gb, int ldg, bf16_t* __restrict__ Ob, int ldo, int seq, char* lds) {
+                                          const bf16_t* __restrict__ Gb, int ldg, bf16_t* __restrict__ Ob, int ldo, int seq, char* lds, float* __restrict__ Opart, float* __restrict__ MLpart) {
   int tid = threadIdx.x; asm volatile("" : "+v"(tid));
   const int wid = tid >> 6, lane = tid & 63, r32 = lane & 31, hi = lane >> 5;
   bf16_t* V_lds = (bf16_t*)lds; bf16_t* K_lds = (bf16_t*)(lds + 2 * SHM_V);
@@ -456,7 +471,8 @@
   for (int d0 = 0; d0 < 8; ++d0) qr[d0] = *reinterpret_cast<const bf16x8*>(Qw + d0 * 16);
   const int sr = tid >> 4, sc = (tid & 15) * 8, vst0 = v_st(sr, sc), vst1 = v_st(32 + sr, sc);
   const int vb0 = (int)(uintptr_t)V_lds + v_rd_base(lane);
-  struct { bf16x8 vs0, vs1, ks0, ks1; } sr_[2];
+  constexpr int SDEPTH = 1;
+  struct { bf16x8 vs0, vs1, ks0, ks1; } sr_[SDEPTH];
   const unsigned kvoff0 = (unsigned)(sr * ldk + sc) * 2u, kvoff1 = kvoff0 + (unsigned)(64 * ldk);
 #define SLOAD(i, k0) do { const char* vb_ = (const char*)Vh + (size_t)(k0) * ldk * 2; const char* kb_ = (const char*)Kh + (size_t)(k0) * ldk * 2; \
     sr_[i].vs0 = *reinterpret_cast<const bf16x8*>(vb_ + kvoff0); sr_[i].vs1 = *reinterpret_cast<const bf16x8*>(vb_ + kvoff1); \
@@ -465,25 +481,25 @@
     *(bf16x8*)((char*)V_lds + (b) * SHM_V + vst1) = sr_[i].vs1; int kc = sc * 2;               \
     *(bf16x8*)((char*)K_lds + (b) * SHM_K + KSWZ(sr, kc)) = sr_[i].ks0;                       \
     *(bf16x8*)((char*)K_lds + (b) * SHM_K + KSWZ(32 + sr, kc)) = sr_[i].ks1; } while (0)
-#define SWAIT() asm volatile("s_waitcnt vmcnt(4)" ::: "memory")
+#define SWAIT() do { if constexpr (SDEPTH == 2) asm volatile("s_waitcnt vmcnt(4)" ::: "memory"); else asm volatile("s_waitcnt vmcnt(0)" ::: "memory"); } while (0)
 #define RESC(a) do { if (__any((a) < 1.f)) { if (hi == 0) al_l[r32] = (a); asm volatile("s_waitcnt lgkmcnt(0)" ::: "memory"); \
     _Pragma("unroll") for (int d = 0; d < 4; ++d) _Pragma("unroll") for (int r = 0; r < 16; ++r) o[d][r] *= al_l[crow(r, hi)]; } } while (0)
   f32x16 pA0, pA1, pB0, pB1; float mnA, mnB, alA, alB; bf16x8 pa0, pa1, pa2, pa3; const int NTL = seq / KVBLK;
-  constexpr int SE = 0, SO = 1;
+  constexpr int SE = 0, SO = SDEPTH - 1;
   SLOAD(SE, 0); asm volatile("s_waitcnt vmcnt(0)" ::: "memory"); SWRITE(0, SE); __syncthreads();
   qkt(pA0, pA1, K_lds, qr, r32, hi); partialSM(pA0, pA1, m_reg, mnA, alA);
-  SLOAD(SO, KVBLK); if (2 < NTL) SLOAD(SE, 2 * KVBLK);
+  SLOAD(SO, KVBLK); if constexpr (SDEPTH == 2) { if (2 < NTL) SLOAD(SE, 2 * KVBLK); }
   SWAIT(); SWRITE(1, SO); __syncthreads();
   for (int j = 1; j + 1 < NTL; j += 2) {
     SBAR(); qkt(pB0, pB1, (bf16_t*)((char*)K_lds + SHM_K), qr, r32, hi);
     finishSM(pA0, pA1, alA, l_reg, pa0, pa1, pa2, pa3); SBAR();
-    SLOAD(SO, (j + 2) * KVBLK); SBAR();
+    SLOAD(SO, (j + SDEPTH) * KVBLK); SBAR();
     pv_d0(o, vb0, pa0, pa1, pa2, pa3); partialSM(pB0, pB1, m_reg, mnB, alB);
     __syncthreads(); SWAIT(); SWRITE(0, SE);
     RESC(alB); __syncthreads();
     SBAR(); qkt(pA0, pA1, K_lds, qr, r32, hi);
     finishSM(pB0, pB1, alB, l_reg, pa0, pa1, pa2, pa3); SBAR();
-    if (j + 3 < NTL) SLOAD(SE, (j + 3) * KVBLK); SBAR();
+    if (SDEPTH == 1 || j + 3 < NTL) SLOAD(SE, (j + 1 + SDEPTH) * KVBLK); SBAR();
     pv_d0(o, vb0 + (int)SHM_V, pa0, pa1, pa2, pa3); partialSM(pA0, pA1, m_reg, mnA, alA);
     __syncthreads(); SWAIT(); SWRITE(1, SO);
     RESC(alA); __syncthreads();
@@ -494,15 +510,37 @@
   __syncthreads(); RESC(alB);
   finishSM(pB0, pB1, alB, l_reg, pa0, pa1, pa2, pa3); SBAR();
   pv_d0(o, vb0 + (int)SHM_V, pa0, pa1, pa2, pa3);
+  if (Opart) {
+    float* Ow = Opart + (long)(wid * QBLK) * D;
+#pragma unroll
+    for (int r = 0; r < 16; ++r) { const int orow = crow(r, hi);
+#pragma unroll
+      for (int d0 = 0; d0 < 4; ++d0) Ow[orow * D + d0 * 32 + r32] = o[d0][r]; }
+    if (hi == 0) *(f32x2*)(MLpart + (wid * QBLK + r32) * 2) = (f32x2){m_reg, l_reg};
+    __syncthreads();
+    return;
+  }
   if (hi == 0) li_l[r32] = l_reg; asm volatile("s_waitcnt lgkmcnt(0)" ::: "memory");
   float rli[16];
 #pragma unroll
   for (int r = 0; r < 16; ++r) rli[r] = __builtin_amdgcn_rcpf(li_l[crow(r, hi)]);
   bf16_t* Ow = Ob + (long)(wid * QBLK) * ldo; const bf16_t* Gw = Gb + (long)(wid * QBLK) * ldg;
-#pragma unroll
-  for (int r = 0; r < 16; ++r) { const int orow = crow(r, hi);
-#pragma unroll
-    for (int d0 = 0; d0 < 4; ++d0) Ow[(long)orow * ldo + d0 * 32 + r32] = (bf16_t)f2bf(o[d0][r] * rli[r] * bf2f(Gw[(long)orow * ldg + d0 * 32 + r32])); }
+  bf16_t* stg = K_lds + wid * 2048;
+#pragma unroll
+  for (int ph = 0; ph < 2; ++ph) {
+#pragma unroll
+    for (int r = 0; r < 16; ++r) { const int orow = crow(r, hi);
+#pragma unroll
+      for (int dd = 0; dd < 2; ++dd) stg[orow * 64 + dd * 32 + r32] = (bf16_t)f2bf(o[2 * ph + dd][r] * rli[r]); }
+    asm volatile("s_waitcnt lgkmcnt(0)" ::: "memory");
+#pragma unroll
+    for (int i = 0; i < 4; ++i) { const int row = i * 8 + (lane >> 3), ch = lane & 7;
+      const u32x4 ov = *(const u32x4*)(stg + row * 64 + ch * 8), g = *(const u32x4*)(Gw + (long)row * ldg + ph * 64 + ch * 8);
+      u32x4 w; w.x = cvt_pk(bflo(ov.x) * bflo(g.x), bfhi(ov.x) * bfhi(g.x)); w.y = cvt_pk(bflo(ov.y) * bflo(g.y), bfhi(ov.y) * bfhi(g.y));
+      w.z = cvt_pk(bflo(ov.z) * bflo(g.z), bfhi(ov.z) * bfhi(g.z)); w.w = cvt_pk(bflo(ov.w) * bflo(g.w), bfhi(ov.w) * bfhi(g.w));
+      *(u32x4*)(Ow + (long)row * ldo + ph * 64 + ch * 8) = w; }
+    asm volatile("s_waitcnt lgkmcnt(0)" ::: "memory");
+  }
   __syncthreads();
 #undef SLOAD
 #undef SWRITE
@@ -522,6 +560,10 @@
     int tid = threadIdx.x; asm volatile("" : "+v"(tid));
     const int lane = tid & 63, wave = __builtin_amdgcn_readfirstlane(tid >> 6);
     const float* cw = p.in[12] + (size_t)layer * 3 * 3072; const float* cb = p.in[13] + layer * 3072;
+    u32x4 d[NP];
+    { const unsigned char* Tsrc = (const unsigned char*)(Tl + (size_t)(cg * 32 + wave * 4) * (2 * L));
+#pragma unroll
+      for (int i = 0; i < NP; ++i) d[i] = *(const u32x4*)(Tsrc + i * 1024 + lane * 16); }
     {
         const int q = tid >> 2, oct = tid & 3, n = q >> 2, c = q & 3, T0 = n * 32 + c * 8, ch0 = cg * 32 + oct * 8;
         if (tid < 16) *(LAS unsigned*)(lds + ZERO_OFF + tid * 4) = 0u;
@@ -534,11 +576,15 @@
             if (ok) { r1[j] = *(const u32x4*)(src + (long)(j - 1) * DIN + DHY); r2[j] = *(const u32x4*)(src + (long)(j - 1) * DIN + 2 * DHY); }
             else { r1[j] = (u32x4){0u, 0u, 0u, 0u}; r2[j] = (u32x4){0u, 0u, 0u, 0u}; }
         }
+        f32x4 W1[3][2], W2[3][2], B1[2], B2[2];
+#pragma unroll
+        for (int i = 0; i < 2; ++i) { B1[i] = *(const f32x4*)(cb + DHY + ch0 + 4 * i); B2[i] = *(const f32x4*)(cb + 2 * DHY + ch0 + 4 * i);
+#pragma unroll
+            for (int tp = 0; tp < 3; ++tp) { W1[tp][i] = *(const f32x4*)(cw + tp * 3072 + DHY + ch0 + 4 * i); W2[tp][i] = *(const f32x4*)(cw + tp * 3072 + 2 * DHY + ch0 + 4 * i); } }
 #pragma unroll
         for (int cc = 0; cc < 8; ++cc) {
-            const int ch = ch0 + cc;
-            const float w10 = cw[DHY + ch], w11 = cw[3072 + DHY + ch], w12 = cw[2 * 3072 + DHY + ch], b1 = cb[DHY + ch];
-            const float w20 = cw[2 * DHY + ch], w21 = cw[3072 + 2 * DHY + ch], w22 = cw[2 * 3072 + 2 * DHY + ch], b2 = cb[2 * DHY + ch];
+            const float w10 = W1[0][cc >> 2][cc & 3], w11 = W1[1][cc >> 2][cc & 3], w12 = W1[2][cc >> 2][cc & 3], b1 = B1[cc >> 2][cc & 3];
+            const float w20 = W2[0][cc >> 2][cc & 3], w21 = W2[1][cc >> 2][cc & 3], w22 = W2[2][cc >> 2][cc & 3], b2 = B2[cc >> 2][cc & 3];
             float x1[10], x2[10];
 #pragma unroll
             for (int j = 0; j < 10; ++j) { const unsigned a = r1[j][cc >> 1], b = r2[j][cc >> 1]; x1[j] = (cc & 1) ? bfhi(a) : bflo(a); x2[j] = (cc & 1) ? bfhi(b) : bflo(b); }
@@ -555,10 +601,6 @@
         const int r = lane & 31, h = lane >> 5, e = r & 1;
         for (int ci = 0; ci < 4; ++ci) {
             const int chl = wave * 4 + ci, ch = cg * 32 + chl;
-            const unsigned char* Tsrc = (const unsigned char*)(Tl + (size_t)ch * (2 * L));
-            u32x4 d[NP];
-#pragma unroll
-            for (int i = 0; i < NP; ++i) d[i] = *(const u32x4*)(Tsrc + i * 1024 + lane * 16);
 #pragma unroll
             for (int i = 0; i < NP; ++i) {
                 *(LAS u32x4*)(tw + i * 1024 + lane * 16) = d[i];
@@ -570,6 +612,9 @@
                 o[2] = __builtin_amdgcn_alignbit(d[i].w, d[i].z, 16); o[3] = __builtin_amdgcn_alignbit(nx, d[i].w, 16);
             }
             LDS_WAIT(); __builtin_amdgcn_wave_barrier();
+            if (ci < 3) { const unsigned char* Tsrc = (const unsigned char*)(Tl + (size_t)(ch + 1) * (2 * L));
+#pragma unroll
+                for (int i = 0; i < NP; ++i) d[i] = *(const u32x4*)(Tsrc + i * 1024 + lane * 16); }
             const LAS unsigned char* aBase = tw + e * C1OFF + ((((L - r - e) >> 1) + 4 * h) << 2);
             const LAS unsigned char* zc = lds + Z_OFF + chl * 2048;
             f32x16 acc0 = {}, acc1 = {};
@@ -601,33 +646,98 @@
         f32x4 w0[2], w1[2], w2[2], bb[2];
 #pragma unroll
         for (int i = 0; i < 2; ++i) { w0[i] = *(const f32x4*)(cw + ch0 + 4 * i); w1[i] = *(const f32x4*)(cw + 3072 + ch0 + 4 * i); w2[i] = *(const f32x4*)(cw + 2 * 3072 + ch0 + 4 * i); bb[i] = *(const f32x4*)(cb + ch0 + 4 * i); }
-#pragma unroll 2
-        for (int it = 0; it < 8; ++it) {
-            const int T = (tid >> 2) + 128 * it, n = T >> 5, i = T & 31;
-            const bf16_t* src = P + (size_t)(base + T) * DIN + OFF_HY + ch0;
-            const bool has_prev = (T & (L - 1)) != 0, has_next = ((T + 1) & (L - 1)) != 0;
-            const u32x4 xc = *(const u32x4*)src;
-            u32x4 xp = {0u, 0u, 0u, 0u}, xn = {0u, 0u, 0u, 0u};
-            if (has_prev) xp = *(const u32x4*)(src - DIN);
-            if (has_next) xn = *(const u32x4*)(src + DIN);
-            const u32x4 gh = *(const u32x4*)(P + (size_t)(base + T) * DIN + OFF_GH + ch0);
-            const LAS unsigned char* yb = lds + Z_OFF + (oct * 8) * 2048 + n * 64 + (((i >> 3) ^ ((n >> 2) & 3)) << 4) + (i & 7) * 2;
-            float o[8];
-#pragma unroll
-            for (int cc = 0; cc < 8; ++cc) {
-                const unsigned a = xp[cc >> 1], b = xc[cc >> 1], c2 = xn[cc >> 1], g = gh[cc >> 1];
-                const float fp = (cc & 1) ? bfhi(a) : bflo(a), fc = (cc & 1) ? bfhi(b) : bflo(b), fn = (cc & 1) ? bfhi(c2) : bflo(c2), fg = (cc & 1) ? bfhi(g) : bflo(g);
-                const float x0 = bb[cc >> 2][cc & 3] + w0[cc >> 2][cc & 3] * fp + w1[cc >> 2][cc & 3] * fc + w2[cc >> 2][cc & 3] * fn;
-                const float y = bf2f(*(const LAS unsigned short*)(yb + cc * 2048));
-                o[cc] = x0 * y * fg;
+        for (int it0 = 0; it0 < 8; it0 += 4) {
+            u32x4 xp[4], xc[4], xn[4], gh[4];
+#pragma unroll
+            for (int q = 0; q < 4; ++q) {
+                const int T = (tid >> 2) + 128 * (it0 + q);
+                const bf16_t* src = P + (size_t)(base + T) * DIN + OFF_HY + ch0;
+                const bool has_prev = (T & (L - 1)) != 0, has_next = ((T + 1) & (L - 1)) != 0;
+                xc[q] = *(const u32x4*)src;
+                xp[q] = *(const u32x4*)(has_prev ? src - DIN : src);
+                xn[q] = *(const u32x4*)(has_next ? src + DIN : src);
+                if (!has_prev) xp[q] = (u32x4){0u, 0u, 0u, 0u};
+                if (!has_next) xn[q] = (u32x4){0u, 0u, 0u, 0u};
+                gh[q] = *(const u32x4*)(P + (size_t)(base + T) * DIN + OFF_GH + ch0);
             }
-            u32x4 w; w.x = cvt_pk(o[0], o[1]); w.y = cvt_pk(o[2], o[3]); w.z = cvt_pk(o[4], o[5]); w.w = cvt_pk(o[6], o[7]);
-            *(u32x4*)(HM + (size_t)(base + T) * DM + DHY + ch0) = w;
+#pragma unroll
+            for (int q = 0; q < 4; ++q) {
+                const int T = (tid >> 2) + 128 * (it0 + q), n = T >> 5, i = T & 31;
+                const LAS unsigned char* yb = lds + Z_OFF + (oct * 8) * 2048 + n * 64 + (((i >> 3) ^ ((n >> 2) & 3)) << 4) + (i & 7) * 2;
+                float o[8];
+#pragma unroll
+                for (int cc = 0; cc < 8; ++cc) {
+                    const unsigned a = xp[q][cc >> 1], b = xc[q][cc >> 1], c2 = xn[q][cc >> 1], g = gh[q][cc >> 1];
+                    const float fp = (cc & 1) ? bfhi(a) : bflo(a), fc = (cc & 1) ? bfhi(b) : bflo(b), fn = (cc & 1) ? bfhi(c2) : bflo(c2), fg = (cc & 1) ? bfhi(g) : bflo(g);
+                    const float x0 = bb[cc >> 2][cc & 3] + w0[cc >> 2][cc & 3] * fp + w1[cc >> 2][cc & 3] * fc + w2[cc >> 2][cc & 3] * fn;
+                    const float y = bf2f(*(const LAS unsigned short*)(yb + cc * 2048));
+                    o[cc] = x0 * y * fg;
+                }
+                u32x4 w; w.x = cvt_pk(o[0], o[1]); w.y = cvt_pk(o[2], o[3]); w.z = cvt_pk(o[4], o[5]); w.w = cvt_pk(o[6], o[7]);
+                *(u32x4*)(HM + (size_t)(base + T) * DM + DHY + ch0) = w;
+            }
         }
     }
     __syncthreads();
 }
 }
+
+__device__ __forceinline__ void prep_wave_items(const Params& p, int l, bool do_gemv, bool do_win, bool do_wout, bool do_common, int widx, int nw, int lane,
+                                                LAS float* scr, const LAS float* sc, unsigned char* ws) {
+    bf16_t* WinT = (bf16_t*)(ws + WS_WIN); bf16_t* WoutT = (bf16_t*)(ws + WS_WOUT); bf16_t* KL = (bf16_t*)(ws + WS_KL); bf16_t* VL = (bf16_t*)(ws + WS_VL);
+    float* modp = (float*)(ws + WS_MODP); float* rope = (float*)(ws + WS_ROPE);
+    constexpr int I_WIN = (DM / 64) * (DIN / 64), I_WOUT = (DM / 64) * (DM / 64), I_CACHE = 2 * 2 * 2 * PAST, I_ROPE = LS;
+    const int n_gemv = do_gemv ? 24 * MODP : 0, n_win = do_win ? I_WIN : 0, n_wout = do_wout ? I_WOUT : 0, n_common = do_common ? I_CACHE + I_ROPE : 0;
+    const int total = n_gemv + n_win + n_wout + n_common;
+    for (int it = widx; it < total; it += nw) {
+        int r = it;
+        if (r < n_gemv) {
+            const int kc = r % MODP, nc = r / MODP;
+            const float* w = p.in[7] + ((size_t)l * DM + kc * (DM / MODP)) * (3 * DM) + nc * 256 + lane * 4;
+            f32x4 a0 = {0.f, 0.f, 0.f, 0.f}, a1 = a0, a2 = a0;
+#pragma unroll 16
+            for (int k = 0; k < DM / MODP; ++k) {
+                const f32x4 wv = *(const f32x4*)(w + (size_t)k * (3 * DM));
+                const int kk = kc * (DM / MODP) + k;
+                a0 += wv * sc[kk]; a1 += wv * sc[DM + kk]; a2 += wv * sc[2 * DM + kk];
+            }
+            float* o = modp + ((size_t)(l * MODP + kc) * 3) * (3 * DM) + nc * 256 + lane * 4;
+            *(f32x4*)o = a0; *(f32x4*)(o + 3 * DM) = a1; *(f32x4*)(o + 2 * 3 * DM) = a2;
+            continue;
+        }
+        r -= n_gemv;
+        if (r < n_win) { p0_transpose_item(p.in[9] + (size_t)l * DM * DIN, DM, DIN, WinT + (size_t)l * DIN * DM, scr, r, lane); continue; }
+        r -= n_win;
+        if (r < n_wout) { p0_transpose_item(p.in[21] + (size_t)l * DM * DM, DM, DM, WoutT + (size_t)l * DM * DM, scr, r, lane); continue; }
+        r -= n_wout;
+        if (r < I_CACHE) {
+            const int s_ = r % PAST, l2 = (r / PAST) & 1, b = (r / (2 * PAST)) & 1, which = r / (4 * PAST);
+            const float* src = p.in[2 + which] + (((size_t)b * 2 + l2) * PAST + s_) * DKV + lane * 8;
+            const f32x4 v0 = *(const f32x4*)src, v1 = *(const f32x4*)(src + 4);
+            u32x4 w; w.x = pk2(v0[0], v0[1]); w.y = pk2(v0[2], v0[3]); w.z = pk2(v1[0], v1[1]); w.w = pk2(v1[2], v1[3]);
+            bf16_t* dst = (which ? VL : KL) + (((size_t)l2 * 2 + b) * KVL + LS + s_) * DKV + lane * 8;
+            *(u32x4*)dst = w;
+            continue;
+        }
+        r -= I_CACHE;
+        {
+            const int t = r; const float rowp = (float)(t / 64), colp = (float)(t % 64);
+            const float invf = powf(10000.f, -(float)(lane & 31) / 32.f);
+            const float ang = (lane < 32 ? rowp : colp) * invf;
+            *(f32x2*)(rope + ((size_t)t * 64 + lane) * 2) = (f32x2){cosf(ang), sinf(ang)};
+        }
+    }
+}
+__device__ __forceinline__ void mod_reduce(const Params& p, int l, int idx, unsigned char* ws) {
+    const float* modp = (const float*)(ws + WS_MODP); float* modf = (float*)(ws + WS_MODF);
+    if (idx < 3 * 3 * DM) {
+        const int n = idx % (3 * DM), j = idx / (3 * DM); float sacc = p.in[8][l * 3 * DM + n];
+#pragma unroll 8
+        for (int q = 0; q < MODP; ++q) sacc += modp[((size_t)(l * MODP + q) * 3 + j) * (3 * DM) + n];
+        modf[(size_t)l * 3 * 3 * DM + idx] = sacc;
+    }
+}
+#define LOAD_SILU_C(sc_) do { for (int i_ = tid; i_ < DM; i_ += NT) { (sc_)[i_] = silu_f(p.in[5][i_]); (sc_)[DM + i_] = silu_f(p.in[4][i_]); (sc_)[2 * DM + i_] = silu_f(p.in[4][DM + i_]); } __syncthreads(); } while (0)
 
 #define XB_TMO      128
 #define XB_XCNT(j)  (256  + 64 * (j))
@@ -700,6 +810,7 @@
 #define GRID_SYNC() do { XcdBarrier gb_; gb_.bar = (unsigned*)(p.ws + WS_BAR); gb_.x = xb_xcc_id(); gb_.st = (volatile LAS unsigned*)(lds + MISC_OFF); xcd_barrier(gb_); } while (0)
     const int wave = __builtin_amdgcn_readfirstlane(threadIdx.x >> 6);
     const int G = gridDim.x, bx = blockIdx.x, vcu = (G % 8 == 0) ? (bx % 8) * (G / 8) + bx / 8 : bx;
+    const bool split = (G == 256);
     const int gw = wave * G + vcu, NGW = G * NW;
 #define PHASE_IDS() int tid = threadIdx.x; asm volatile("" : "+v"(tid)); const int lane = tid & 63; (void)lane; int gwp = gw; asm volatile("" : "+s"(gwp)); (void)gwp
 #define WS_PTRS() unsigned char* ws = p.ws; asm volatile("" : "+s"(ws)); \
@@ -714,67 +825,21 @@
         LAS float* scr = (LAS float*)(lds + wave * 8448);
         LAS float* sc = (LAS float*)(lds + 8 * 8448);
         LAS float* fscr = (LAS float*)(lds + 8 * 8448 + 3 * DM * 4);
-        for (int i = tid; i < DM; i += NT) { sc[i] = silu_f(p.in[5][i]); sc[DM + i] = silu_f(p.in[4][i]); sc[2 * DM + i] = silu_f(p.in[4][DM + i]); }
-        __syncthreads();
+        LOAD_SILU_C(sc);
         for (int fi = vcu; fi < 160; fi += G) {
             const int l = fi / 80; int r = fi % 80; int L, dir, ci; bf16_t* T = Tt + (size_t)l * T_LAYER;
             if (r < 16) { L = 256; dir = r / 8; ci = r % 8; } else { r -= 16; L = 1024; dir = r / 32; ci = r % 32; T += (size_t)DHY * 512; }
             if (dir == 0) filter_item<0>(p, l, L, ci, T, fscr); else filter_item<1>(p, l, L, ci, T, fscr);
         }
-        constexpr int I_GEMV = 2 * 24 * MODP;
-        constexpr int I_WIN = (DM / 64) * (DIN / 32), I_WOUT = (DM / 64) * (DM / 32);
-        constexpr int I_CACHE = 2 * 2 * 2 * PAST, I_ROPE = LS;
-        constexpr int I_TOTAL = I_GEMV + 2 * I_WIN + 2 * I_WOUT + I_CACHE + I_ROPE;
-        for (int it = gwp; it < I_TOTAL; it += NGW) {
-            int r = it;
-            if (r < I_GEMV) {
-                const int kc = r % MODP, nc = (r / MODP) % 24, l = r / (MODP * 24);
-                const float* w = p.in[7] + ((size_t)l * DM + kc * 256) * (3 * DM) + nc * 256 + lane * 4;
-                f32x4 a0 = {0.f, 0.f, 0.f, 0.f}, a1 = a0, a2 = a0;
-#pragma unroll 8
-                for (int k = 0; k < 256; ++k) {
-                    const f32x4 wv = *(const f32x4*)(w + (size_t)k * (3 * DM));
-                    const int kk = kc * 256 + k;
-                    a0 += wv * sc[kk]; a1 += wv * sc[DM + kk]; a2 += wv * sc[2 * DM + kk];
-                }
-                float* o = modp + ((size_t)(l * MODP + kc) * 3) * (3 * DM) + nc * 256 + lane * 4;
-                *(f32x4*)o = a0; *(f32x4*)(o + 3 * DM) = a1; *(f32x4*)(o + 2 * 3 * DM) = a2;
-                continue;
-            }
-            r -= I_GEMV;
-            if (r < 2 * I_WIN) { const int l = r / I_WIN; p0_transpose_item(p.in[9] + (size_t)l * DM * DIN, DM, DIN, WinT + (size_t)l * DIN * DM, scr, r % I_WIN, lane); continue; }
-            r -= 2 * I_WIN;
-            if (r < 2 * I_WOUT) { const int l = r / I_WOUT; p0_transpose_item(p.in[21] + (size_t)l * DM * DM, DM, DM, WoutT + (size_t)l * DM * DM, scr, r % I_WOUT, lane); continue; }
-            r -= 2 * I_WOUT;
-            if (r < I_CACHE) {
-                const int s = r % PAST, l = (r / PAST) & 1, b = (r / (2 * PAST)) & 1, which = r / (4 * PAST);
-                const float* src = p.in[2 + which] + (((size_t)b * 2 + l) * PAST + s) * DKV + lane * 8;
-                const f32x4 v0 = *(const f32x4*)src, v1 = *(const f32x4*)(src + 4);
-                u32x4 w; w.x = pk2(v0[0], v0[1]); w.y = pk2(v0[2], v0[3]); w.z = pk2(v1[0], v1[1]); w.w = pk2(v1[2], v1[3]);
-                bf16_t* dst = (which ? VL : KL) + (((size_t)l * 2 + b) * KVL + LS + s) * DKV + lane * 8;
-                *(u32x4*)dst = w;
-                continue;
-            }
-            r -= I_CACHE;
-            {
-                const int t = r; const float rowp = (float)(t / 64), colp = (float)(t % 64);
-                const float invf = powf(10000.f, -(float)(lane & 31) / 32.f);
-                const float ang = (lane < 32 ? rowp : colp) * invf;
-                *(f32x2*)(rope + ((size_t)t * 64 + lane) * 2) = (f32x2){cosf(ang), sinf(ang)};
-            }
-        }
+        prep_wave_items(p, 0, true, true, true, true, gwp, NGW, lane, scr, sc, ws);
+        if (!split) prep_wave_items(p, 1, true, true, true, false, gwp, NGW, lane, scr, sc, ws);
     GRID_SYNC();
     }
 
     {
         PHASE_IDS(); WS_PTRS();
-        const int idx = vcu * NT + tid;
-        if (idx < 2 * 3 * 3 * DM) {
-            const int n = idx % (3 * DM), j = (idx / (3 * DM)) % 3, l = idx / (9 * DM); float sacc = p.in[8][l * 3 * DM + n];
-#pragma unroll
-            for (int q = 0; q < MODP; ++q) sacc += modp[((size_t)(l * MODP + q) * 3 + j) * (3 * DM) + n];
-            modf[idx] = sacc;
-        }
+        mod_reduce(p, 0, vcu * NT + tid, ws);
+        if (!split) mod_reduce(p, 1, vcu * NT + tid, ws);
     }
     GRID_SYNC();
 
@@ -782,24 +847,36 @@
         for (int rep = 0; rep < 1 + DUP_PA; ++rep) {
             PHASE_IDS(); WS_PTRS();
             const float* ng = p.in[6] + layer * DM;
-            for (int row = gwp; row < NTOK; row += NGW) {
-                const float* xr = layer == 0 ? (row < NCTX ? x_prompt + (size_t)row * DM : x_sample + (size_t)(row - NCTX) * DM) : XB + (size_t)row * DM;
-                const int j = row < NCTX ? 0 : 1 + (row - NCTX) / LS;
-                const float* mrow = modf + ((size_t)layer * 3 + j) * (3 * DM);
-                f32x4 v[8]; float ss = 0.f;
-#pragma unroll
-                for (int i = 0; i < 8; ++i) { v[i] = *(const f32x4*)(xr + 4 * lane + 256 * i); ss += (v[i][0] * v[i][0] + v[i][1] * v[i][1]) + (v[i][2] * v[i][2] + v[i][3] * v[i][3]); }
-                ss = wave_sum(ss, lane);
-                const float rs = rsqrtf(ss * (1.f / DM) + EPS);
-#pragma unroll
-                for (int i = 0; i < 8; ++i) {
-                    const int col = 4 * lane + 256 * i;
-                    const f32x4 gg = *(const f32x4*)(ng + col);
-                    const f32x4 sh = *(const f32x4*)(mrow + col), scl = *(const f32x4*)(mrow + DM + col);
-                    const f32x4 h = v[i] * rs * gg * (scl + 1.f) + sh;
-                    u32x2 w; w.x = pk2(h[0], h[1]); w.y = pk2(h[2], h[3]);
-                    *(u32x2*)(HM + (size_t)row * DM + col) = w;
-                }
+            for (int row0 = gwp; row0 < NTOK; row0 += RIF * NGW) {
+                f32x4 v[RIF][8];
+#pragma unroll
+                for (int r = 0; r < RIF; ++r) { const int rw = row0 + r * NGW, row = rw < NTOK ? rw : NTOK - 1;
+                    const float* xr = layer == 0 ? (row < NCTX ? x_prompt + (size_t)row * DM : x_sample + (size_t)(row - NCTX) * DM) : XB + (size_t)row * DM;
+                    const GAS f32x4* xg = (const GAS f32x4*)xr + lane;
+#pragma unroll
+                    for (int i = 0; i < 8; ++i) v[r][i] = xg[64 * i]; }
+                asm volatile("" ::: "memory");
+#pragma unroll
+                for (int r = 0; r < RIF; ++r) { const int row = row0 + r * NGW;
+                    if (row < NTOK) {
+                        const int j = row < NCTX ? 0 : 1 + (row - NCTX) / LS;
+                        const float* mrow = modf + ((size_t)layer * 3 + j) * (3 * DM);
+                        float ss = 0.f;
+#pragma unroll
+                        for (int i = 0; i < 8; ++i) ss += (v[r][i][0] * v[r][i][0] + v[r][i][1] * v[r][i][1]) + (v[r][i][2] * v[r][i][2] + v[r][i][3] * v[r][i][3]);
+                        ss = wave_sum(ss, lane);
+                        const float rs = rsqrtf(ss * (1.f / DM) + EPS);
+#pragma unroll
+                        for (int i = 0; i < 8; ++i) {
+                            const int col = 4 * lane + 256 * i;
+                            const f32x4 gg = *(const f32x4*)(ng + col);
+                            const f32x4 sh = *(const f32x4*)(mrow + col), scl = *(const f32x4*)(mrow + DM + col);
+                            const f32x4 h = v[r][i] * rs * gg * (scl + 1.f) + sh;
+                            u32x2 w; w.x = cvt_pk(h[0], h[1]); w.y = cvt_pk(h[2], h[3]);
+                            *(u32x2*)(HM + (size_t)row * DM + col) = w;
+                            if (i & 1) asm volatile("" ::: "memory");
+                        }
+                    } }
             }
         GRID_SYNC();
         }
@@ -810,6 +887,12 @@
             pg8::StaticOrder S; S.init(NTOK, DIN, G, bx);
             EpiInProj E{P, KL + (size_t)layer * 2 * KVL * DKV, VL + (size_t)layer * 2 * KVL * DKV, p.out, p.in[10] + layer * HD, p.in[11] + layer * HD, rope, (LAS float*)(lds + XCH_OFF), layer};
             pg8::gemm_phase<EpiInProj, pg8::StaticOrder>(lds, g, S, E);
+            if (split && layer == 0 && bx >= 160) {
+                PHASE_IDS();
+                LAS float* scr = (LAS float*)(lds + wave * 8448); LAS float* sc = (LAS float*)(lds + 8 * 8448);
+                LOAD_SILU_C(sc);
+                prep_wave_items(p, 1, true, true, false, false, wave * 96 + (bx - 160), 96 * NW, lane, scr, sc, ws);
+            }
         GRID_SYNC();
         }
 
@@ -817,19 +900,44 @@
             WS_PTRS();
             const bf16_t* KLl = KL + (size_t)layer * 2 * KVL * DKV; const bf16_t* VLl = VL + (size_t)layer * 2 * KVL * DKV;
             const bf16_t* T256 = Tt + (size_t)layer * T_LAYER; const bf16_t* T1024 = T256 + (size_t)DHY * 512;
-            for (int slot = bx; slot < 448; slot += G) {
-                if (slot < 192) {
-                    const bf16_t *Qb, *Kh, *Vh, *Gb; bf16_t* Ob; int ldk, seq;
-                    if (slot < 64) { const int b = slot >> 5, h = (slot >> 2) & 7, qb = slot & 3, kv = h >> 1; const size_t tok0 = NCTX + b * LS + qb * 256;
+            float* Opart = (float*)(ws + WS_OPART); float* MLp = (float*)(ws + WS_ML);
+            for (int slot = bx; slot < 512; slot += G) {
+                const int rnd = slot >> 8, i = slot & 255;
+                int kind = -1, u = 0;
+                if (rnd == 0) { if (i < 128) { kind = 0; u = i; } else if (i < 192) { kind = 2; u = i - 128; } else { kind = 1; u = 2 * (i - 192); } }
+                else if (rnd == 1) { if (i < 128) { kind = 3; u = i; } else if (i >= 192) { kind = 1; u = 2 * (i - 192) + 1; } }
+                if (kind == 0 || kind == 1) {
+                    const bf16_t *Qb, *Kh, *Vh, *Gb; bf16_t* Ob; int ldk, seq; float* Op = nullptr; float* Mp = nullptr;
+                    if (kind == 0) { const int un = u >> 1, half = u & 1, b = un >> 5, h = (un >> 2) & 7, qb = un & 3, kv = h >> 1; const size_t tok0 = NCTX + b * LS + qb * 256;
                         Qb = P + tok0 * DIN + h * HD; Gb = P + tok0 * DIN + OFF_GA + h * HD; Ob = HM + tok0 * DM + h * HD;
-                        Kh = KLl + (size_t)b * KVL * DKV + kv * HD; Vh = VLl + (size_t)b * KVL * DKV + kv * HD; ldk = DKV; seq = KVL; }
-                    else { const int u = slot - 64, b = u >> 3, h = u & 7, kv = h >> 1; const size_t tok0 = (size_t)b * CS;
+                        Kh = KLl + ((size_t)b * KVL + half * (KVL / 2)) * DKV + kv * HD; Vh = VLl + ((size_t)b * KVL + half * (KVL / 2)) * DKV + kv * HD; ldk = DKV; seq = KVL / 2;
+                        Op = Opart + (size_t)u * 256 * HD; Mp = MLp + (size_t)u * 256 * 2; }
+                    else { const int b = u >> 3, h = u & 7, kv = h >> 1; const size_t tok0 = (size_t)b * CS;
                         Qb = P + tok0 * DIN + h * HD; Gb = P + tok0 * DIN + OFF_GA + h * HD; Ob = HM + tok0 * DM + h * HD;
                         Kh = P + tok0 * DIN + OFF_K + kv * HD; Vh = P + tok0 * DIN + OFF_V + kv * HD; ldk = DIN; seq = CS; }
-                    for (int r2 = 0; r2 < 1 + DUP_ATT; ++r2) att::attn_body(Qb, DIN, Kh, Vh, ldk, Gb, DIN, Ob, DM, seq, (char*)lds_raw);
-                } else if (slot < 256) { const int u = slot - 192; for (int r2 = 0; r2 < 1 + DUP_HY; ++r2) hy::unit<1024>(p, layer, (4 + (u >> 5)) * 1024, u & 31, lds, P, HM, T1024); }
-                else if (slot >= 320) { const int u = slot - 320; for (int r2 = 0; r2 < 1 + DUP_HY; ++r2) hy::unit<256>(p, layer, (u >> 5) * 1024, u & 31, lds, P, HM, T256); }
+                    for (int r2 = 0; r2 < 1 + DUP_ATT; ++r2) att::attn_body(Qb, DIN, Kh, Vh, ldk, Gb, DIN, Ob, DM, seq, (char*)lds_raw, Op, Mp);
+                } else if (kind == 2) { for (int r2 = 0; r2 < 1 + DUP_HY; ++r2) hy::unit<1024>(p, layer, (4 + (u >> 5)) * 1024, u & 31, lds, P, HM, T1024); }
+                else if (kind == 3) { for (int r2 = 0; r2 < 1 + DUP_HY; ++r2) hy::unit<256>(p, layer, (u >> 5) * 1024, u & 31, lds, P, HM, T256); }
             }
+        GRID_SYNC();
+        {
+            PHASE_IDS();
+            const int sub = tid & 15, rl = tid >> 4;
+            for (int rb = vcu; rb < 64 * 8; rb += G) {
+                const int un = rb >> 3, row = (rb & 7) * 32 + rl;
+                const int b = un >> 5, h = (un >> 2) & 7, qb = un & 3; const size_t tok = NCTX + b * LS + qb * 256 + row;
+                const f32x2 ml0 = *(const f32x2*)(MLp + ((size_t)(2 * un) * 256 + row) * 2), ml1 = *(const f32x2*)(MLp + ((size_t)(2 * un + 1) * 256 + row) * 2);
+                const float M = fmaxf(ml0[0], ml1[0]), f0 = __expf(att::SCALE * (ml0[0] - M)), f1 = __expf(att::SCALE * (ml1[0] - M));
+                const float inv = 1.f / (f0 * ml0[1] + f1 * ml1[1]), w0 = f0 * inv, w1 = f1 * inv;
+                const float* o0 = Opart + ((size_t)(2 * un) * 256 + row) * HD + sub * 8; const float* o1 = o0 + (size_t)256 * HD;
+                const f32x4 a0 = *(const f32x4*)o0, a1 = *(const f32x4*)(o0 + 4), b0 = *(const f32x4*)o1, b1 = *(const f32x4*)(o1 + 4);
+                const u32x4 g = *(const u32x4*)(P + tok * DIN + OFF_GA + h * HD + sub * 8);
+                const f32x4 r0 = a0 * w0 + b0 * w1, r1 = a1 * w0 + b1 * w1;
+                u32x4 w; w.x = cvt_pk(r0[0] * bflo(g.x), r0[1] * bfhi(g.x)); w.y = cvt_pk(r0[2] * bflo(g.y), r0[3] * bfhi(g.y));
+                w.z = cvt_pk(r1[0] * bflo(g.z), r1[1] * bfhi(g.z)); w.w = cvt_pk(r1[2] * bflo(g.w), r1[3] * bfhi(g.w));
+                *(u32x4*)(HM + tok * DM + h * HD + sub * 8) = w;
+            }
+        }
         GRID_SYNC();
         }
 
@@ -839,6 +947,12 @@
             pg8::StaticOrder S; S.init(NTOK, DM, G, bx);
             EpiOutProj E{layer == 0 ? x_prompt : XB, layer == 0 ? x_sample : XB + (size_t)NCTX * DM, XB, modf + (size_t)layer * 3 * 3 * DM};
             pg8::gemm_phase<EpiOutProj, pg8::StaticOrder>(lds, g, S, E);
+            if (split && layer == 0 && bx >= 192) {
+                PHASE_IDS();
+                LAS float* scr = (LAS float*)(lds + wave * 8448);
+                prep_wave_items(p, 1, false, false, true, false, wave * 64 + (bx - 192), 64 * NW, lane, scr, (const LAS float*)scr, ws);
+                mod_reduce(p, 1, (bx - 192) * NT + tid, ws);
+            }
         GRID_SYNC();
         }
     }
@@ -847,15 +961,24 @@
     {
         PHASE_IDS(); WS_PTRS();
         const float* fg = p.in[22];
-        for (int row = gwp; row < NTOK; row += NGW) {
-            const float* xr = XB + (size_t)row * DM;
-            f32x4 v[8]; float ss = 0.f;
-#pragma unroll
-            for (int i = 0; i < 8; ++i) { v[i] = *(const f32x4*)(xr + 4 * lane + 256 * i); ss += (v[i][0] * v[i][0] + v[i][1] * v[i][1]) + (v[i][2] * v[i][2] + v[i][3] * v[i][3]); }
-            ss = wave_sum(ss, lane);
-            const float rs = rsqrtf(ss * (1.f / DM) + EPS);
-#pragma unroll
-            for (int i = 0; i < 8; ++i) { const int col = 4 * lane + 256 * i; *(f32x4*)(p.out + (size_t)row * DM + col) = v[i] * rs * *(const f32x4*)(fg + col); }
+        for (int row0 = gwp; row0 < NTOK; row0 += RIF * NGW) {
+            f32x4 v[RIF][8];
+#pragma unroll
+            for (int r = 0; r < RIF; ++r) { const int rw = row0 + r * NGW, row = rw < NTOK ? rw : NTOK - 1;
+#pragma unroll
+                for (int i = 0; i < 8; ++i) v[r][i] = *(const f32x4*)(XB + (size_t)row * DM + 4 * lane + 256 * i); }
+            asm volatile("" ::: "memory");
+#pragma unroll
+            for (int r = 0; r < RIF; ++r) { const int row = row0 + r * NGW;
+                if (row < NTOK) {
+                    float ss = 0.f;
+#pragma unroll
+                    for (int i = 0; i < 8; ++i) ss += (v[r][i][0] * v[r][i][0] + v[r][i][1] * v[r][i][1]) + (v[r][i][2] * v[r][i][2] + v[r][i][3] * v[r][i][3]);
+                    ss = wave_sum(ss, lane);
+                    const float rs = rsqrtf(ss * (1.f / DM) + EPS);
+#pragma unroll
+                    for (int i = 0; i < 8; ++i) { const int col = 4 * lane + 256 * i; *(f32x4*)(p.out + (size_t)row * DM + col) = v[r][i] * rs * *(const f32x4*)(fg + col); if (i & 1) asm volatile("" ::: "memory"); }
+                } }
         }
     }
 }
```

New measurement: 821.9 us. Within noise of the previous version (-1.3%).
